# Performance work log

Measured on AMD Instinct MI355X. Metric: run time of the kernel, lower is better.

The kernel has to match this reference:

```python
"""Hybrid causal decoder trunk: 4 layers with Hymba-style parallel head groups.

Each layer: RMSNorm -> one combined input projection whose columns are split among
three token mixers (dilated sliding-window attention, MoBA block-sparse attention,
NSA native sparse attention) -> concatenation of all head outputs -> one output
projection -> residual add; then RMSNorm -> gated ConvFFN (causal depthwise conv,
width 3) -> residual add. One T5 relative-position bias table is shared by all layers.
A final RMSNorm is applied.

Inputs:  x (BATCH, SEQ, D_MODEL) float32 plus learned parameters (see setup_inputs).
Output:  (BATCH, SEQ, D_MODEL).
"""
import math
import jax, jax.numpy as jnp
from jax import lax

D_MODEL = 2048
BATCH = 2
SEQ = 8192
DEPTH = 4

HEAD_DIM = 64
Q_CHUNK = 128
A_CONFIGS = ((128, 1), (512, 4), (2048, 16))
N_A_GROUPS = len(A_CONFIGS)
A_HEADS_PER_GROUP = 4
A_HEADS = N_A_GROUPS * A_HEADS_PER_GROUP
A_BLOCK = 128
B_HEADS = 8
MOBA_BLOCK = 256
MOBA_TOPK = 3
C_KV_HEADS = 3
C_GROUP = 4
C_HEADS = C_KV_HEADS * C_GROUP
CMP_STRIDE = 16
CMP_LEN = 2 * CMP_STRIDE
CMP_HIDDEN = 128
SLC_BLOCK = 64
SLC_TOPN = 16
WIN = 512
FORCE_SCORE = 1e9
N_HEADS = A_HEADS + B_HEADS + C_HEADS
MIX_WIDTH = N_HEADS * HEAD_DIM
A_WIDTH = 3 * A_HEADS * HEAD_DIM
B_WIDTH = 3 * B_HEADS * HEAD_DIM
C_Q_WIDTH = C_HEADS * HEAD_DIM
C_KV_WIDTH = 6 * C_KV_HEADS * HEAD_DIM
C_GATE_WIDTH = 3 * C_HEADS
IN_WIDTH = A_WIDTH + B_WIDTH + C_Q_WIDTH + C_KV_WIDTH + C_GATE_WIDTH
D_FF = 5632
CONV_WIDTH = 3
N_BUCKETS = 32
T5_MAX_DIST = 2048
EPS = 1e-6
NEG = -1e30
Q_SCALE = HEAD_DIM ** -0.5


def rmsnorm(x, g):
    x32 = x.astype(jnp.float32)
    y = x32 * lax.rsqrt(jnp.mean(x32 * x32, axis=-1, keepdims=True) + EPS)
    return (y * g.astype(jnp.float32)).astype(x.dtype)


def t5_bucket(dist):
    """Causal T5 bucket of distance t - s (negative distances map to bucket 0; masked anyway)."""
    n = jnp.maximum(dist, 0)
    max_exact = N_BUCKETS // 2
    nf = jnp.maximum(n, 1).astype(jnp.float32)
    large = max_exact + (jnp.log(nf / max_exact) / math.log(T5_MAX_DIST / max_exact)
                         * (N_BUCKETS - max_exact)).astype(jnp.int32)
    large = jnp.minimum(large, N_BUCKETS - 1)
    return jnp.where(n < max_exact, n, large)


def masked_softmax(s, mask):
    """Softmax over the last axis in float32; returns probabilities and log-sum-exp."""
    s32 = jnp.where(mask, s.astype(jnp.float32), NEG)
    m = jnp.max(s32, axis=-1, keepdims=True)
    e = jnp.where(mask, jnp.exp(s32 - m), 0.0)
    den = jnp.sum(e, axis=-1, keepdims=True)
    p = e / jnp.maximum(den, 1e-30)
    lse = m[..., 0] + jnp.log(jnp.maximum(den[..., 0], 1e-30))
    return p, lse


def dilated_group(q, k, v, window, dilation, tbl):
    """q,k,v: (B,S,H,dh); query t attends t, t-d, ..., t-window. Keys gathered by stride
    (residue classes mod d), then banded blocks inside each class."""
    B, S, H, dh = q.shape
    L = S // dilation
    nq = -(-L // A_BLOCK)
    Lp = nq * A_BLOCK
    nback = window // dilation

    def to_class(t):
        t = t.reshape(B, L, dilation, H, dh).transpose(0, 2, 3, 1, 4)
        return jnp.pad(t, ((0, 0), (0, 0), (0, 0), (0, Lp - L), (0, 0)))

    def band(t):
        tp = jnp.pad(t, ((0, 0), (0, 0), (0, 0), (A_BLOCK, 0), (0, 0)))
        prev = tp[:, :, :, :Lp].reshape(B, dilation, H, nq, A_BLOCK, dh)
        cur = t.reshape(B, dilation, H, nq, A_BLOCK, dh)
        return jnp.concatenate([prev, cur], axis=4)

    qb = to_class(q).reshape(B, dilation, H, nq, A_BLOCK, dh)
    kb = band(to_class(k))
    vb = band(to_class(v))
    a = jnp.arange(A_BLOCK)[:, None]
    bk = jnp.arange(2 * A_BLOCK)[None, :]
    rel = a + A_BLOCK - bk
    key_idx = jnp.arange(nq)[:, None, None] * A_BLOCK - A_BLOCK + bk[None]
    mask = (rel >= 0)[None] & (rel <= nback)[None] & (key_idx >= 0)
    bias = tbl[:, t5_bucket(rel * dilation)]
    s = jnp.einsum('bdhnqe,bdhnke->bdhnqk', qb, kb) + bias[:, None]
    p, lse = masked_softmax(s, mask)
    o = jnp.einsum('bdhnqk,bdhnke->bdhnqe', p.astype(v.dtype), vb)
    o = o.reshape(B, dilation, H, Lp, dh)[:, :, :, :L].transpose(0, 3, 1, 2, 4).reshape(B, S, H, dh)
    lse = lse.reshape(B, dilation, H, Lp)[:, :, :, :L].transpose(0, 3, 1, 2).reshape(B, S, H)
    return o, lse


def dilated_mixer(pA, tbl_a):
    """pA: (B,S,groups,3,Hg,dh). Group outputs are weighted by their share of the softmax
    denominators (per head slot) and concatenated."""
    B, S = pA.shape[:2]
    outs, lses = [], []
    for g, (w, d) in enumerate(A_CONFIGS):
        o, lse = dilated_group(pA[:, :, g, 0] * Q_SCALE, pA[:, :, g, 1], pA[:, :, g, 2], w, d,
                               tbl_a[g * A_HEADS_PER_GROUP:(g + 1) * A_HEADS_PER_GROUP])
        outs.append(o)
        lses.append(lse)
    alpha = jax.nn.softmax(jnp.stack(lses, axis=2), axis=2)
    o = jnp.stack(outs, axis=2) * alpha[..., None].astype(outs[0].dtype)
    return o.reshape(B, S, A_HEADS * HEAD_DIM)


def moba_mixer(q, k, v, tbl):
    """q,k,v: (B,S,H,dh). Each query: top-3 fully-past blocks by q.mean(k_block) + own block."""
    B, S, H, dh = q.shape
    q, k, v = (t.transpose(0, 2, 1, 3) for t in (q, k, v))
    nb = -(-S // MOBA_BLOCK)
    Sp = nb * MOBA_BLOCK
    kp = jnp.pad(k, ((0, 0), (0, 0), (0, Sp - S), (0, 0)))
    vp = jnp.pad(v, ((0, 0), (0, 0), (0, Sp - S), (0, 0)))
    kb = kp.reshape(B, H, nb, MOBA_BLOCK, dh)
    vb = vp.reshape(B, H, nb, MOBA_BLOCK, dh)
    kmean = jnp.mean(kb.astype(jnp.float32), axis=3).astype(k.dtype)
    topk = min(MOBA_TOPK, nb)
    ar_b = jnp.arange(B)[:, None, None, None]
    ar_h = jnp.arange(H)[None, :, None, None]
    blk_off = jnp.arange(MOBA_BLOCK)

    def chunk(c):
        start = c * Q_CHUNK
        t = start + jnp.arange(Q_CHUNK)
        ob = start // MOBA_BLOCK
        qc = lax.dynamic_slice_in_dim(q, start, Q_CHUNK, axis=2)
        gate = jnp.einsum('bhqe,bhne->bhqn', qc, kmean).astype(jnp.float32)
        past = jnp.arange(nb) < ob
        gate = jnp.where(past, gate, NEG)
        _, idx = lax.top_k(gate, topk)
        sel_ok = idx < ob
        ks = kb[ar_b, ar_h, idx].reshape(B, H, Q_CHUNK, topk * MOBA_BLOCK, dh)
        vs = vb[ar_b, ar_h, idx].reshape(B, H, Q_CHUNK, topk * MOBA_BLOCK, dh)
        pos_s = (idx[..., None] * MOBA_BLOCK + blk_off).reshape(B, H, Q_CHUNK, topk * MOBA_BLOCK)
        mask_s = jnp.repeat(sel_ok, MOBA_BLOCK, axis=-1)
        ko = lax.dynamic_slice_in_dim(kp, ob * MOBA_BLOCK, MOBA_BLOCK, axis=2)
        vo = lax.dynamic_slice_in_dim(vp, ob * MOBA_BLOCK, MOBA_BLOCK, axis=2)
        pos_o = ob * MOBA_BLOCK + blk_off
        mask_o = jnp.broadcast_to(pos_o[None, :] <= t[:, None], (B, H, Q_CHUNK, MOBA_BLOCK))
        s_s = (jnp.einsum('bhqe,bhqke->bhqk', qc, ks)
               + tbl[ar_h, t5_bucket(t[None, None, :, None] - pos_s)])
        s_o = (jnp.einsum('bhqe,bhke->bhqk', qc, ko)
               + tbl[:, t5_bucket(t[:, None] - pos_o[None, :])][None])
        p, _ = masked_softmax(jnp.concatenate([s_s, s_o], -1), jnp.concatenate([mask_s, mask_o], -1))
        p = p.astype(v.dtype)
        n_sel = topk * MOBA_BLOCK
        return (jnp.einsum('bhqk,bhqke->bhqe', p[..., :n_sel], vs)
                + jnp.einsum('bhqk,bhke->bhqe', p[..., n_sel:], vo))

    outs = lax.map(chunk, jnp.arange(S // Q_CHUNK))
    return outs.transpose(1, 0, 3, 2, 4).reshape(B, S, H * dh)


def nsa_mixer(q, kvC, gates, cmp_w1, cmp_w2, cmp_pe, tbl):
    """q: (B,S,HC,dh); kvC: (B,S,6,KV,dh) = k/v of cmp, slc, win branches; gates: (B,S,HC,3)."""
    B, S, _, dh = q.shape
    KV, G = C_KV_HEADS, C_GROUP
    q = q.reshape(B, S, KV, G, dh).transpose(0, 2, 3, 1, 4)
    k_cmp, v_cmp, k_slc, v_slc, k_win, v_win = (kvC[:, :, i].transpose(0, 2, 1, 3) for i in range(6))
    gates = gates.reshape(B, S, KV, G, 3).transpose(0, 2, 3, 1, 4)
    n_cmp = S // CMP_STRIDE - 1
    n_slc = S // SLC_BLOCK
    n_sel = min(SLC_TOPN, n_slc)

    def compress(t, w1, w2, pe):
        sub = t.reshape(B, KV, S // CMP_STRIDE, CMP_STRIDE, dh)
        blocks = jnp.concatenate([sub[:, :, :-1], sub[:, :, 1:]], axis=3) + pe
        return jax.nn.gelu(blocks.reshape(B, KV, n_cmp, CMP_LEN * dh) @ w1) @ w2

    kc = compress(k_cmp, cmp_w1[0], cmp_w2[0], cmp_pe[0])
    vc = compress(v_cmp, cmp_w1[1], cmp_w2[1], cmp_pe[1])
    cmp_end = jnp.arange(n_cmp) * CMP_STRIDE + CMP_LEN - 1
    ci = jnp.arange(n_cmp)[:, None] * CMP_STRIDE
    sj = jnp.arange(n_slc)[None, :] * SLC_BLOCK
    overlap = ((ci < sj + SLC_BLOCK) & (ci + CMP_LEN > sj)).astype(jnp.float32)
    ksb = k_slc.reshape(B, KV, n_slc, SLC_BLOCK, dh)
    vsb = v_slc.reshape(B, KV, n_slc, SLC_BLOCK, dh)
    kwp = jnp.pad(k_win, ((0, 0), (0, 0), (WIN, 0), (0, 0)))
    vwp = jnp.pad(v_win, ((0, 0), (0, 0), (WIN, 0), (0, 0)))
    tbl_kgn = tbl.reshape(KV, G, N_BUCKETS)
    tbl_kng = tbl_kgn.transpose(0, 2, 1)
    ar_b = jnp.arange(B)[:, None, None, None]
    ar_kv = jnp.arange(KV)[None, :, None, None]
    slc_off = jnp.arange(SLC_BLOCK)
    jj = jnp.arange(n_slc)[None, :]

    def chunk(c):
        start = c * Q_CHUNK
        t = start + jnp.arange(Q_CHUNK)
        qc = lax.dynamic_slice_in_dim(q, start, Q_CHUNK, axis=3)
        s_c = jnp.einsum('bkgqe,bkne->bkgqn', qc, kc)
        p_c, _ = masked_softmax(s_c, cmp_end[None, :] <= t[:, None])
        o_c = jnp.einsum('bkgqn,bkne->bkgqe', p_c.astype(v_cmp.dtype), vc)
        imp = jnp.einsum('bkgqn,nj->bkqj', p_c, overlap)
        own = (t // SLC_BLOCK)[:, None]
        valid = jj <= own
        forced = (jj == 0) | (jj == own) | (jj == own - 1)
        score = jnp.where(valid, jnp.where(forced, FORCE_SCORE, imp), -1.0)
        _, idx = lax.top_k(score, n_sel)
        ks = ksb[ar_b, ar_kv, idx].reshape(B, KV, Q_CHUNK, n_sel * SLC_BLOCK, dh)
        vs = vsb[ar_b, ar_kv, idx].reshape(B, KV, Q_CHUNK, n_sel * SLC_BLOCK, dh)
        pos = (idx[..., None] * SLC_BLOCK + slc_off).reshape(B, KV, Q_CHUNK, n_sel * SLC_BLOCK)
        dist = t[None, None, :, None] - pos
        bias_s = tbl_kng[ar_kv, t5_bucket(dist)].transpose(0, 1, 4, 2, 3)
        s_s = jnp.einsum('bkgqe,bkqse->bkgqs', qc, ks) + bias_s
        p_s, _ = masked_softmax(s_s, (dist >= 0)[:, :, None])
        o_s = jnp.einsum('bkgqs,bkqse->bkgqe', p_s.astype(v_slc.dtype), vs)
        kw = lax.dynamic_slice_in_dim(kwp, start, Q_CHUNK + WIN, axis=2)
        vw = lax.dynamic_slice_in_dim(vwp, start, Q_CHUNK + WIN, axis=2)
        pos_w = start - WIN + jnp.arange(Q_CHUNK + WIN)
        dist_w = t[:, None] - pos_w[None, :]
        mask_w = (dist_w >= 0) & (dist_w < WIN) & (pos_w[None, :] >= 0)
        s_w = jnp.einsum('bkgqe,bkse->bkgqs', qc, kw) + tbl_kgn[:, :, t5_bucket(dist_w)]
        p_w, _ = masked_softmax(s_w, mask_w)
        o_w = jnp.einsum('bkgqs,bkse->bkgqe', p_w.astype(v_win.dtype), vw)
        g = lax.dynamic_slice_in_dim(gates, start, Q_CHUNK, axis=3).astype(o_c.dtype)
        return g[..., 0:1] * o_c + g[..., 1:2] * o_s + g[..., 2:3] * o_w

    outs = lax.map(chunk, jnp.arange(S // Q_CHUNK))
    return outs.transpose(1, 0, 4, 2, 3, 5).reshape(B, S, C_HEADS * dh)


def conv_ffn(h, w_up, conv_w, conv_b, w_down):
    S = h.shape[1]
    u = h @ w_up
    up = jnp.pad(u, ((0, 0), (CONV_WIDTH - 1, 0), (0, 0)))
    acc = conv_b
    for j in range(CONV_WIDTH):
        acc = acc + conv_w[j] * up[:, CONV_WIDTH - 1 - j:CONV_WIDTH - 1 - j + S]
    a, g = jnp.split(acc, 2, axis=-1)
    return (jax.nn.silu(g) * a) @ w_down


def setup_inputs(seed: int = 0) -> dict:
    key = jax.random.key(seed)
    ks = jax.random.split(key, 14)
    nrm = jax.random.normal
    f32 = jnp.float32
    return {
        "x": nrm(ks[0], (BATCH, SEQ, D_MODEL), f32),
        "rel_table": 0.5 * nrm(ks[1], (N_HEADS, N_BUCKETS), f32),
        "w_in": nrm(ks[2], (DEPTH, D_MODEL, IN_WIDTH), f32) * D_MODEL ** -0.5,
        "w_out": nrm(ks[3], (DEPTH, MIX_WIDTH, D_MODEL), f32) * MIX_WIDTH ** -0.5,
        "cmp_w1": nrm(ks[4], (DEPTH, 2, CMP_LEN * HEAD_DIM, CMP_HIDDEN), f32) * (CMP_LEN * HEAD_DIM) ** -0.5,
        "cmp_w2": nrm(ks[5], (DEPTH, 2, CMP_HIDDEN, HEAD_DIM), f32) * CMP_HIDDEN ** -0.5,
        "cmp_pe": 0.5 * nrm(ks[6], (DEPTH, 2, CMP_LEN, HEAD_DIM), f32),
        "norm_attn": 1.0 + 0.05 * nrm(ks[7], (DEPTH, D_MODEL), f32),
        "norm_mlp": 1.0 + 0.05 * nrm(ks[8], (DEPTH, D_MODEL), f32),
        "w_up": nrm(ks[9], (DEPTH, D_MODEL, 2 * D_FF), f32) * D_MODEL ** -0.5,
        "conv_w": nrm(ks[10], (DEPTH, CONV_WIDTH, 2 * D_FF), f32) * CONV_WIDTH ** -0.5,
        "conv_b": 0.02 * nrm(ks[11], (DEPTH, 2 * D_FF), f32),
        "w_down": nrm(ks[12], (DEPTH, D_FF, D_MODEL), f32) * D_FF ** -0.5,
        "norm_final": 1.0 + 0.05 * nrm(ks[13], (D_MODEL,), f32),
    }


def reference(x, rel_table, w_in, w_out, cmp_w1, cmp_w2, cmp_pe, norm_attn, norm_mlp,
              w_up, conv_w, conv_b, w_down, norm_final):
    B, S, _ = x.shape
    tbl_a = rel_table[:A_HEADS]
    tbl_b = rel_table[A_HEADS:A_HEADS + B_HEADS]
    tbl_c = rel_table[A_HEADS + B_HEADS:]
    for l in range(DEPTH):
        h = rmsnorm(x, norm_attn[l])
        proj = h @ w_in[l]
        pA = proj[..., :A_WIDTH].reshape(B, S, N_A_GROUPS, 3, A_HEADS_PER_GROUP, HEAD_DIM)
        pB = proj[..., A_WIDTH:A_WIDTH + B_WIDTH].reshape(B, S, 3, B_HEADS, HEAD_DIM)
        pC = proj[..., A_WIDTH + B_WIDTH:]
        o_a = dilated_mixer(pA, tbl_a)
        o_b = moba_mixer(pB[:, :, 0] * Q_SCALE, pB[:, :, 1], pB[:, :, 2], tbl_b)
        q_c = pC[..., :C_Q_WIDTH].reshape(B, S, C_HEADS, HEAD_DIM) * Q_SCALE
        kv_c = pC[..., C_Q_WIDTH:C_Q_WIDTH + C_KV_WIDTH].reshape(B, S, 6, C_KV_HEADS, HEAD_DIM)
        g_c = jax.nn.sigmoid(pC[..., C_Q_WIDTH + C_KV_WIDTH:].reshape(B, S, C_HEADS, 3))
        o_c = nsa_mixer(q_c, kv_c, g_c, cmp_w1[l], cmp_w2[l], cmp_pe[l], tbl_c)
        x = x + jnp.concatenate([o_a, o_b, o_c], axis=-1) @ w_out[l]
        h = rmsnorm(x, norm_mlp[l])
        x = x + conv_ffn(h, w_up[l], conv_w[l], conv_b[l], w_down[l])
    return rmsnorm(x, norm_final)
```

## Files before the change

kernel.hip:

```cpp
#include <hip/hip_runtime.h>
#include <hip/hip_cooperative_groups.h>
#include <cstdio>
#include <cstdint>
namespace cg = cooperative_groups;
namespace pg8 {
#define PG8_LAS __attribute__((address_space(3)))
typedef unsigned short bf16_t;
typedef short bf16x8 __attribute__((ext_vector_type(8)));
typedef float f32x4 __attribute__((ext_vector_type(4)));
typedef unsigned u32x4 __attribute__((ext_vector_type(4)));
constexpr int BM = 256, BK = 64, HALF = 128, HTB = HALF * BK * 2  , STAGE_BYTES = 8 * HTB, NXCD = 8, WGM = 8;

__host__ __device__ __forceinline__ int lds_byte(int r, int c) { const int st = (r >> 4) * 2 + (c >> 5), rr = r & 15, cc = c & 31, ob = rr * 64 + cc * 2; return st * 1024 + (ob ^ (((ob >> 9) & 1) << 5)); }
__host__ __device__ __forceinline__ void stage_rc(int b, int& R, int& C) { const int st = b / 1024, sb = b % 1024, swz = sb ^ (((sb >> 9) & 1) << 5); R = (st >> 1) * 16 + swz / 64; C = (st & 1) * 32 + (swz % 64) / 2; }
__host__ __device__ __forceinline__ int perm32(int rho) { const int n = rho >> 4, i = rho & 15; return 8 * (i >> 2) + 4 * n + (i & 3); }

struct Unit { int pm, pn; };
struct Gemm { const bf16_t* A; const bf16_t* Bt; int M, N, K; };

struct StaticOrder {
    int nM, nN, nwg, G, c;
    __host__ __device__ void init(int M, int N, int G_, int c_) { nM = M / BM; nN = N / BM; nwg = nM * nN; G = G_; c = c_; }
    __host__ __device__ bool next(int i, Unit& u) const {
        const long L = (long)i * G + c; if (L >= nwg) return false;
        int wgid = (int)L; { const int q = nwg / NXCD, r = nwg % NXCD, xcd = wgid % NXCD, off = wgid / NXCD; wgid = (xcd < r ? xcd * (q + 1) : r * (q + 1) + (xcd - r) * q) + off; }
        const int nig = WGM * nN, gid = wgid / nig, fm = gid * WGM, gsz = (nM - fm) < WGM ? (nM - fm) : WGM;
        u.pm = fm + ((wgid % nig) % gsz); u.pn = (wgid % nig) / gsz; return true;
    }
    __device__ __forceinline__ void a_ready(const Unit&) const {}
    __device__ __forceinline__ void done(const Unit&) const {}
};
typedef float f32x2 __attribute__((ext_vector_type(2)));
typedef __bf16 bf16x2_pk __attribute__((ext_vector_type(2)));
__device__ __forceinline__ unsigned cvt_pk_bf16(float lo, float hi) { f32x2 v = {lo, hi}; bf16x2_pk b = __builtin_convertvector(v, bf16x2_pk); return __builtin_bit_cast(unsigned, b); }
__device__ __forceinline__ float row_rstd(const float* ssp, int row) {
    const f32x4* p = (const f32x4*)(ssp + (size_t)row * 32); float s = 0.f;
#pragma unroll
    for (int i = 0; i < 8; ++i) { const f32x4 v = p[i]; s += (v[0] + v[1]) + (v[2] + v[3]); }
    return 1.0f / sqrtf(s * (1.0f / 2048.0f) + 1e-6f);
}
struct EpiScaleBf16 {
    static constexpr bool PERM = true, AFTER_DRAIN = false;
    bf16_t* O; int ldc; const float* ssp;
    __device__ __forceinline__ void operator()(const f32x4 (&acc)[2][2][4][2], const Unit& u, int wr, int wc, int fr, int fq) const {
        const int lane = fq * 16 + fr;
        const int rbase = u.pm * BM + wr * 64;
        f32x4 t[2][8];
#pragma unroll
        for (int j = 0; j < 2; ++j) { const int q = 2 * lane + j; const int row = rbase + (q >> 6) * HALF + (q & 63);
            const f32x4* p = (const f32x4*)(ssp + (size_t)row * 32);
#pragma unroll
            for (int i = 0; i < 8; ++i) t[j][i] = p[i]; }
        __builtin_amdgcn_sched_barrier(0);
        float rsv[2];
#pragma unroll
        for (int j = 0; j < 2; ++j) { float sm = 0.f;
#pragma unroll
            for (int i = 0; i < 8; ++i) sm += (t[j][i][0] + t[j][i][1]) + (t[j][i][2] + t[j][i][3]);
            rsv[j] = 1.0f / sqrtf(sm * (1.0f / 2048.0f) + 1e-6f); }
        const int row0 = rbase + fr; const int col0 = u.pn * BM + wc * 32 + 8 * fq;
#pragma unroll
        for (int ai = 0; ai < 2; ++ai)
#pragma unroll
            for (int m = 0; m < 4; ++m) { const int q = ai * 64 + m * 16 + fr; const float v0 = __shfl(rsv[0], q >> 1), v1 = __shfl(rsv[1], q >> 1); const float rs = (q & 1) ? v1 : v0;
                bf16_t* rowp = O + (size_t)(row0 + ai * HALF + m * 16) * ldc + col0;
#pragma unroll
                for (int bj = 0; bj < 2; ++bj) { const f32x4 v0_ = acc[ai][bj][m][0] * rs, v1_ = acc[ai][bj][m][1] * rs; u32x4 w;
                    w.x = cvt_pk_bf16(v0_[0], v0_[1]); w.y = cvt_pk_bf16(v0_[2], v0_[3]); w.z = cvt_pk_bf16(v1_[0], v1_[1]); w.w = cvt_pk_bf16(v1_[2], v1_[3]);
                    *(u32x4*)(rowp + bj * HALF) = w; } }
    }
};
struct EpiResid {
    static constexpr bool PERM = false, AFTER_DRAIN = false;
    const float* base; float* X; bf16_t* XB; float* ssp;
    __device__ __forceinline__ void operator()(const f32x4 (&acc)[2][2][4][2], const Unit& u, int wr, int wc, int fr, int fq) const {
        typedef unsigned u32x2v __attribute__((ext_vector_type(2)));
        const int row0 = u.pm * BM + wr * 64 + fr; const int col0 = u.pn * BM + wc * 32 + 4 * fq;
#pragma unroll
        for (int ai = 0; ai < 2; ++ai) {
            f32x4 bs[4][2][2];
#pragma unroll
            for (int m = 0; m < 4; ++m)
#pragma unroll
                for (int bj = 0; bj < 2; ++bj)
#pragma unroll
                    for (int n = 0; n < 2; ++n) bs[m][bj][n] = *(const f32x4*)(base + (size_t)(row0 + ai * HALF + m * 16) * 2048 + col0 + bj * HALF + n * 16);
            __builtin_amdgcn_sched_barrier(0);
#pragma unroll
            for (int m = 0; m < 4; ++m) { const int row = row0 + ai * HALF + m * 16; const size_t off = (size_t)row * 2048 + col0; float ss = 0.f;
#pragma unroll
                for (int bj = 0; bj < 2; ++bj)
#pragma unroll
                    for (int n = 0; n < 2; ++n) { const size_t o2 = off + bj * HALF + n * 16; const f32x4 v = bs[m][bj][n] + acc[ai][bj][m][n];
                        *(f32x4*)(X + o2) = v; u32x2v w; w.x = cvt_pk_bf16(v[0], v[1]); w.y = cvt_pk_bf16(v[2], v[3]); *(u32x2v*)(XB + o2) = w;
                        ss += (v[0] * v[0] + v[1] * v[1]) + (v[2] * v[2] + v[3] * v[3]); }
                ss += __shfl_xor(ss, 16); ss += __shfl_xor(ss, 32);
                if (fq == 0) ssp[(size_t)row * 32 + u.pn * 4 + wc] = ss; }
            asm volatile("" ::: "memory");
        }
    }
};
template <class Epi, class Sched, bool ALIGN_EPI = false, bool SP2 = false>
__device__ __forceinline__ void gemm_phase(PG8_LAS unsigned char* lds, const Gemm g, const Sched& S, const Epi& E, const int wid_in) {
    int lane_; asm volatile("v_mbcnt_lo_u32_b32 %0, -1, 0\n\tv_mbcnt_hi_u32_b32 %0, -1, %0" : "=v"(lane_)); const int wid = wid_in, lane = lane_, tid = wid * 64 + lane, wr = wid >> 2, wc = wid & 3, fr = lane & 15, fq = lane >> 4;
    const int K = g.K, nt = K / BK;
    unsigned voffA[2], voffB[2];
#pragma unroll
    for (int i = 0; i < 2; ++i) { int R, C; stage_rc(tid * 16 + i * 8192, R, C); const int Rb = Epi::PERM ? ((R & ~31) + perm32(R & 31)) : R;
        voffA[i] = (unsigned)(R * K + C) * 2u; voffB[i] = (unsigned)(Rb * K + C) * 2u; }
    const size_t kstep = (size_t)(BK * 2);
    const size_t hstep = (size_t)HALF * K * 2;
    const size_t tstep = 2 * hstep;
    const unsigned ldsw = (unsigned)wid * 1024u;
    const int aoff = lds_byte(wr * 64 + fr, fq * 8), boff = lds_byte(wc * 32 + fr, fq * 8);
#define PG8_SA(b, h) (((b) * 2 + (h)) * HTB)
#define PG8_SB(b, h) ((4 + (b) * 2 + (h)) * HTB)
#define PG8_STAGE(bufoff, gbase, voff) do { _Pragma("unroll") for (int _i = 0; _i < 2; ++_i) \
        __builtin_amdgcn_global_load_lds((const unsigned*)((const char*)(gbase) + (voff)[_i]), (PG8_LAS unsigned*)(lds + (bufoff) + ldsw + _i * 8192), 16, 0, 0); } while (0)
#define PG8_LDA(dst, b, h) do { _Pragma("unroll") for (int m = 0; m < 4; ++m) _Pragma("unroll") for (int k = 0; k < 2; ++k) dst[m][k] = *(const PG8_LAS bf16x8*)(lds + PG8_SA(b, h) + aoff + m * 2048 + k * 1024); } while (0)
#define PG8_LDB(dst, b, h) do { _Pragma("unroll") for (int n = 0; n < 2; ++n) _Pragma("unroll") for (int k = 0; k < 2; ++k) dst[n][k] = *(const PG8_LAS bf16x8*)(lds + PG8_SB(b, h) + boff + n * 2048 + k * 1024); } while (0)
#define PG8_MMA(ai, bj, At, Bt) do { __builtin_amdgcn_s_setprio(1); _Pragma("unroll") for (int m = 0; m < 4; ++m) _Pragma("unroll") for (int n = 0; n < 2; ++n) _Pragma("unroll") for (int k = 0; k < 2; ++k) \
        acc[ai][bj][m][n] = __builtin_amdgcn_mfma_f32_16x16x32_bf16(Bt[n][k], At[m][k], acc[ai][bj][m][n], 0, 0, 0); __builtin_amdgcn_s_setprio(0); } while (0)
#define PG8_WAIT_V(n) asm volatile("s_waitcnt vmcnt(" #n ")" ::: "memory")
#define PG8_WAIT_L(n) asm volatile("s_waitcnt lgkmcnt(" #n ")" ::: "memory")
#define PG8_BAR __builtin_amdgcn_s_barrier()
#define PG8_SCHED __builtin_amdgcn_sched_barrier(0)
    Unit cur, nxt; int ui = 0;
    if (!S.next(0, cur)) return;
    f32x4 acc[2][2][4][2];
#pragma unroll
    for (int a = 0; a < 2; ++a)
#pragma unroll
        for (int b = 0; b < 2; ++b)
#pragma unroll
            for (int m = 0; m < 4; ++m)
#pragma unroll
                for (int n = 0; n < 2; ++n) acc[a][b][m][n] = (f32x4){0.f, 0.f, 0.f, 0.f};
    bf16x8 At[4][2], B0[2][2], B1[2][2];
    const char* cA = (const char*)g.A + (size_t)cur.pm * tstep; const char* cB = (const char*)g.Bt + (size_t)cur.pn * tstep;
    S.a_ready(cur);
    if constexpr (SP2) {
        PG8_STAGE(PG8_SB(0, 0), cB, voffB); PG8_STAGE(PG8_SB(0, 1), cB + hstep, voffB); PG8_STAGE(PG8_SA(0, 0), cA, voffA); PG8_STAGE(PG8_SA(0, 1), cA + hstep, voffA);
        if (wr == 1) PG8_BAR;
        PG8_WAIT_V(2); PG8_BAR;
        PG8_STAGE(PG8_SB(1, 0), cB + kstep, voffB); PG8_STAGE(PG8_SA(1, 0), cA + kstep, voffA); PG8_STAGE(PG8_SB(1, 1), cB + hstep + kstep, voffB);
        PG8_WAIT_V(6); PG8_BAR;
    } else {
        PG8_STAGE(PG8_SB(0, 0), cB, voffB); PG8_STAGE(PG8_SA(0, 0), cA, voffA); PG8_STAGE(PG8_SB(0, 1), cB + hstep, voffB); PG8_STAGE(PG8_SA(0, 1), cA + hstep, voffA);
        if (wr == 1) PG8_BAR;
        PG8_WAIT_V(4); PG8_BAR;
        PG8_STAGE(PG8_SB(1, 0), cB + kstep, voffB); PG8_STAGE(PG8_SA(1, 0), cA + kstep, voffA); PG8_STAGE(PG8_SB(1, 1), cB + hstep + kstep, voffB);
        PG8_WAIT_V(6); PG8_BAR;
    }
    for (;;) {
        const bool has_next = S.next(ui + 1, nxt);
        const char* nA = has_next ? (const char*)g.A + (size_t)nxt.pm * tstep : cA; const char* nB = has_next ? (const char*)g.Bt + (size_t)nxt.pn * tstep : cB;
        for (int t = 0; t < nt; t += 2) {
            const bool last = (t == nt - 2);
            const char* a1 = cA + (size_t)(t + 1) * kstep;
            const char* a2 = last ? nA : cA + (size_t)(t + 2) * kstep; const char* b2 = last ? nB : cB + (size_t)(t + 2) * kstep;
            const char* a3 = a2 + kstep; const char* b3 = b2 + kstep;
            if (last && has_next) S.a_ready(nxt);
            if constexpr (SP2) {
            PG8_LDB(B0, 0, 0); PG8_LDB(B1, 0, 1); PG8_SCHED; PG8_LDA(At, 0, 0); PG8_STAGE(PG8_SA(1, 1), a1 + hstep, voffA);
            PG8_WAIT_V(8); PG8_WAIT_L(0); PG8_BAR; PG8_MMA(0, 0, At, B0); PG8_MMA(0, 1, At, B1); PG8_BAR; PG8_SCHED;
            PG8_LDA(At, 0, 1); PG8_STAGE(PG8_SB(0, 0), b2, voffB); PG8_STAGE(PG8_SB(0, 1), b2 + hstep, voffB); PG8_STAGE(PG8_SA(0, 0), a2, voffA);
            PG8_WAIT_V(8); PG8_WAIT_L(0); PG8_BAR; PG8_MMA(1, 0, At, B0); PG8_MMA(1, 1, At, B1); PG8_BAR; PG8_SCHED;
            PG8_LDB(B0, 1, 0); PG8_LDB(B1, 1, 1); PG8_SCHED; PG8_LDA(At, 1, 0); PG8_STAGE(PG8_SA(0, 1), a2 + hstep, voffA);
            PG8_WAIT_V(8); PG8_WAIT_L(0); PG8_BAR; PG8_MMA(0, 0, At, B0); PG8_MMA(0, 1, At, B1); PG8_BAR; PG8_SCHED;
            PG8_LDA(At, 1, 1); PG8_STAGE(PG8_SB(1, 0), b3, voffB); PG8_STAGE(PG8_SB(1, 1), b3 + hstep, voffB); PG8_STAGE(PG8_SA(1, 0), a3, voffA);
            PG8_WAIT_V(8); PG8_WAIT_L(0); PG8_BAR; PG8_MMA(1, 0, At, B0); PG8_MMA(1, 1, At, B1); PG8_BAR; PG8_SCHED;
            } else {
            PG8_LDB(B0, 0, 0); PG8_SCHED; PG8_LDA(At, 0, 0); PG8_STAGE(PG8_SA(1, 1), a1 + hstep, voffA);
            PG8_WAIT_L(8); PG8_BAR; PG8_WAIT_L(0); PG8_MMA(0, 0, At, B0); PG8_BAR; PG8_SCHED;
            PG8_LDB(B1, 0, 1); PG8_STAGE(PG8_SB(0, 0), b2, voffB);
            PG8_BAR; PG8_WAIT_L(0); PG8_MMA(0, 1, At, B1); PG8_BAR;
            PG8_LDA(At, 0, 1); PG8_STAGE(PG8_SA(0, 0), a2, voffA);
            PG8_BAR; PG8_WAIT_L(0); PG8_MMA(1, 0, At, B0); PG8_BAR; PG8_SCHED;
            PG8_STAGE(PG8_SB(0, 1), b2 + hstep, voffB);
            PG8_WAIT_V(6); PG8_BAR; PG8_MMA(1, 1, At, B1); PG8_BAR;
            PG8_LDB(B0, 1, 0); PG8_SCHED; PG8_LDA(At, 1, 0); PG8_STAGE(PG8_SA(0, 1), a2 + hstep, voffA);
            PG8_WAIT_L(8); PG8_BAR; PG8_WAIT_L(0); PG8_MMA(0, 0, At, B0); PG8_BAR; PG8_SCHED;
            PG8_LDB(B1, 1, 1); PG8_STAGE(PG8_SB(1, 0), b3, voffB);
            PG8_BAR; PG8_WAIT_L(0); PG8_MMA(0, 1, At, B1); PG8_BAR;
            PG8_LDA(At, 1, 1); PG8_STAGE(PG8_SA(1, 0), a3, voffA);
            PG8_BAR; PG8_WAIT_L(0); PG8_MMA(1, 0, At, B0); PG8_BAR; PG8_SCHED;
            PG8_STAGE(PG8_SB(1, 1), b3 + hstep, voffB);
            PG8_WAIT_V(6); PG8_BAR; PG8_MMA(1, 1, At, B1); PG8_BAR;
            }
        }
        if constexpr (ALIGN_EPI) { if (wr == 0) PG8_BAR; }
        if constexpr (!Epi::AFTER_DRAIN) { E(acc, cur, wr, wc, fr, fq); S.done(cur); }
        if (!has_next) break;
#pragma unroll
        for (int a = 0; a < 2; ++a)
#pragma unroll
            for (int b = 0; b < 2; ++b)
#pragma unroll
                for (int m = 0; m < 4; ++m)
#pragma unroll
                    for (int n = 0; n < 2; ++n) acc[a][b][m][n] = (f32x4){0.f, 0.f, 0.f, 0.f};
        cur = nxt; cA = nA; cB = nB; ++ui;
        if constexpr (ALIGN_EPI) { if (wr == 1) PG8_BAR; }
    }
    PG8_WAIT_V(0);
    if constexpr (!ALIGN_EPI) { if (wr == 0) PG8_BAR; }
    PG8_BAR;
    if constexpr (Epi::AFTER_DRAIN) { E.fused(acc, cur, wr, wc, fr, fq, lds, wid, lane); S.done(cur); }
#undef PG8_SA
#undef PG8_SB
#undef PG8_STAGE
#undef PG8_LDA
#undef PG8_LDB
#undef PG8_MMA
#undef PG8_WAIT_V
#undef PG8_WAIT_L
#undef PG8_BAR
#undef PG8_SCHED
}
}

#define GAS __attribute__((address_space(1)))
#define LAS __attribute__((address_space(3)))
typedef unsigned short bf16_t;
typedef short bf16x8 __attribute__((ext_vector_type(8)));
typedef float f32x4 __attribute__((ext_vector_type(4)));
typedef unsigned u32x4 __attribute__((ext_vector_type(4)));
typedef unsigned u32x2 __attribute__((ext_vector_type(2)));
typedef short s16x4 __attribute__((ext_vector_type(4)));

constexpr int BATCH = 2, SEQ = 8192, DM = 2048, DEPTH = 4, MROWS = BATCH * SEQ;
constexpr int INW = 5796, INP = 5888, DFF = 5632, UPW = 2 * DFF;
constexpr int A_OFF = 0, B_OFF = 2304, CQ_OFF = 3840, CKV_OFF = 4608, CG_OFF = 5760;
constexpr int LUTN = 1536;
constexpr float LOG2E = 1.4426950408889634f, LN2 = 0.6931471805599453f;
constexpr int NTHREADS = 512, NWAVES = 8;

constexpr size_t al256(size_t x) { return (x + 255) & ~(size_t)255; }
constexpr size_t WS_CTL = 0, CTL_BYTES = 1u << 20;
constexpr size_t SZ_WIN = (size_t)INP * DM * 2, SZ_WOUT = (size_t)DM * DM * 2, SZ_WUP = (size_t)UPW * DM * 2, SZ_WDN = (size_t)DM * DFF * 2;
constexpr size_t WS_WIN = CTL_BYTES;
constexpr size_t WS_WOUT = WS_WIN + DEPTH * SZ_WIN;
constexpr size_t WS_WUP = WS_WOUT + DEPTH * SZ_WOUT;
constexpr size_t WS_WDN = WS_WUP + DEPTH * SZ_WUP;
constexpr size_t WS_W1T = WS_WDN + DEPTH * SZ_WDN;
constexpr size_t WS_W2T = WS_W1T + (size_t)DEPTH * 2 * 128 * 2048 * 2;
constexpr size_t WS_CPE = WS_W2T + (size_t)DEPTH * 2 * 64 * 128 * 2;
constexpr size_t WS_GLUT = al256(WS_CPE + (size_t)DEPTH * 2 * 128 * 4);
constexpr size_t WS_X = al256(WS_GLUT + (size_t)32 * LUTN * 4);
constexpr size_t WS_XB = WS_X + (size_t)MROWS * DM * 4;
constexpr size_t WS_SSP = WS_XB + (size_t)MROWS * DM * 2;
constexpr size_t WS_R1 = WS_SSP + (size_t)MROWS * 32 * 4;
constexpr size_t WS_PROJ = WS_R1;
constexpr size_t WS_O = WS_R1 + (size_t)MROWS * INP * 2;
constexpr size_t WS_U = WS_R1;
constexpr size_t SZ_R1 = (size_t)MROWS * UPW * 2;
static_assert((size_t)MROWS * INP * 2 + (size_t)MROWS * DM * 2 <= SZ_R1, "overlay");
constexpr size_t WS_ACT = WS_R1 + SZ_R1;
constexpr size_t WS_TOT = WS_ACT + (size_t)MROWS * DFF * 2;
constexpr size_t WS_LSE = WS_TOT + (size_t)MROWS * 768 * 4;
constexpr size_t WS_KC = WS_LSE + (size_t)MROWS * 12 * 4;
constexpr size_t WS_VC = WS_KC + (size_t)BATCH * 3 * 512 * 64 * 2;
constexpr size_t WS_KMEAN = WS_VC + (size_t)BATCH * 3 * 512 * 64 * 2;
constexpr size_t WS_END = WS_KMEAN + (size_t)BATCH * 8 * 32 * 64 * 4;

constexpr int KP = 160;
constexpr int TILE_B = 64 * KP;
constexpr int L_K0 = 0, L_V0 = TILE_B, L_K1 = 2 * TILE_B, L_V1 = 3 * TILE_B;
constexpr int L_LUT = 4 * TILE_B;
constexpr int L_IMP = L_LUT + 4 * LUTN * 4;
constexpr int L_SEL = L_IMP + 65536;
constexpr int L_TL = L_SEL + 2048;
constexpr int L_MISC = L_TL + 2048;
constexpr int L_WUN = L_MISC + 64;
constexpr int LDS_BYTES = 147456;
static_assert(L_MISC + 256 <= LDS_BYTES, "lds map");

struct Params {
    const float* x; const float* rel; const float* w_in; const float* w_out; const float* cmp_w1; const float* cmp_w2; const float* cmp_pe;
    const float* norm_attn; const float* norm_mlp; const float* w_up; const float* conv_w; const float* conv_b; const float* w_down; const float* norm_final;
    float* out; unsigned char* ws;
};

typedef float f32x2_t __attribute__((ext_vector_type(2))); typedef __bf16 bf16x2_t __attribute__((ext_vector_type(2)));
__device__ __forceinline__ unsigned cvtpk(float lo, float hi) { f32x2_t v = {lo, hi}; bf16x2_t b = __builtin_convertvector(v, bf16x2_t); return __builtin_bit_cast(unsigned, b); }
__device__ __forceinline__ float bf2f(unsigned short b) { return __uint_as_float(((unsigned)b) << 16); }
__device__ __forceinline__ float bflo(unsigned w) { return __uint_as_float(w << 16); }
__device__ __forceinline__ float bfhi(unsigned w) { return __uint_as_float(w & 0xffff0000u); }
__device__ __forceinline__ float fexp2(float x) { return __builtin_amdgcn_exp2f(x); }
__device__ __forceinline__ int lane_id_opaque() { int l_; asm volatile("v_mbcnt_lo_u32_b32 %0, -1, 0\n\tv_mbcnt_hi_u32_b32 %0, -1, %0" : "=v"(l_)); return l_; }
#define LDS_BARRIER() do { asm volatile("s_waitcnt lgkmcnt(0)" ::: "memory"); __builtin_amdgcn_s_barrier(); asm volatile("" ::: "memory"); } while (0)
__device__ __forceinline__ void lds_wait() { asm volatile("s_waitcnt lgkmcnt(0)" ::: "memory"); }
__device__ __forceinline__ s16x4 tr_read(const LAS unsigned char* p) { return __builtin_bit_cast(s16x4, __builtin_amdgcn_ds_read_tr16_b64_v4i16((LAS s16x4*)p)); }
__device__ __forceinline__ f32x4 mfma16(bf16x8 a, bf16x8 b, f32x4 c) { return __builtin_amdgcn_mfma_f32_16x16x32_bf16(a, b, c, 0, 0, 0); }

__device__ __forceinline__ int t5_bucket(int n) {
    if (n < 16) return n < 0 ? 0 : n;
    int b = 16;
    b += n >= 22; b += n >= 30; b += n >= 40; b += n >= 54; b += n >= 73; b += n >= 99; b += n >= 134; b += n >= 182;
    b += n >= 246; b += n >= 332; b += n >= 450; b += n >= 609; b += n >= 825; b += n >= 1117; b += n >= 1513;
    return b;
}
__device__ __forceinline__ bool is_qcol(int n) { return (n < 2304) ? ((n % 768) < 256) : ((n < 2816) || (n >= 3840 && n < 4608)); }

template <int MODE>
__device__ __forceinline__ void p0_item(const float* W, int K, int Nsrc, bf16_t* WT, const float* kscale, LAS float* scr, int kb, int nb, int lane) {
    const int k0 = 64 * kb, n0 = 32 * nb;
    const int nd = n0 + (lane & 31);
    int sc = nd; float cs = 1.f; bool ok = true;
    if (MODE == 0) { ok = nd < INW; if (is_qcol(nd)) cs = 0.125f; }
    if (MODE == 2) { const int pn = nd >> 8, r = nd & 255; sc = (r >= 128 ? DFF : 0) + 128 * pn + (r & 127); }
    float wv[32], kv_[32];
    const float* wp_ = W + (size_t)(k0 + (lane >> 5)) * Nsrc + (ok ? sc : 0);
#pragma unroll
    for (int i = 0; i < 32; ++i) { wv[i] = wp_[(size_t)(2 * i) * Nsrc]; kv_[i] = (MODE != 1) ? kscale[k0 + 2 * i + (lane >> 5)] : 1.f; }
    __builtin_amdgcn_sched_barrier(0);
#pragma unroll
    for (int i = 0; i < 32; ++i) { const int kk = 2 * i + (lane >> 5); scr[kk * 33 + (lane & 31)] = ok ? wv[i] * cs * kv_[i] : 0.f; }
    lds_wait();
    const int c = lane & 7;
#pragma unroll
    for (int j = 0; j < 4; ++j) { const int n = (lane >> 3) + 8 * j; const LAS float* s = scr + (8 * c) * 33 + n;
        u32x4 o; o.x = cvtpk(s[0 * 33], s[1 * 33]); o.y = cvtpk(s[2 * 33], s[3 * 33]); o.z = cvtpk(s[4 * 33], s[5 * 33]); o.w = cvtpk(s[6 * 33], s[7 * 33]);
        *(u32x4*)(WT + (size_t)(n0 + n) * K + k0 + 8 * c) = o; }
    lds_wait();
}

__device__ __forceinline__ void p0_prologue(const Params& P, LAS unsigned char* lds, int tid, int lane, int wave) {
    unsigned char* ws = P.ws;
    LAS float* scr = (LAS float*)(lds + wave * 16384);
    const int G = gridDim.x, gw = blockIdx.x * NWAVES + wave, NGW = G * NWAVES;
    constexpr int I_IN = 32 * (INP / 32), I_OUT = 32 * 64, I_UP = 32 * (UPW / 32), I_DN = (DFF / 64) * 64, I_W1 = 2 * 32 * 4, I_W2 = 2 * 2 * 2;
    constexpr int I_LAYER = I_IN + I_OUT + I_UP + I_DN + I_W1 + I_W2;
    for (int it = gw; it < DEPTH * I_LAYER; it += NGW) {
        const int l = it / I_LAYER; int r = it % I_LAYER;
        if (r < I_IN) { p0_item<0>(P.w_in + (size_t)l * DM * INW, DM, INW, (bf16_t*)(ws + WS_WIN + l * SZ_WIN), P.norm_attn + l * DM, scr, r / (INP / 32), r % (INP / 32), lane); continue; } r -= I_IN;
        if (r < I_OUT) { p0_item<1>(P.w_out + (size_t)l * DM * DM, DM, DM, (bf16_t*)(ws + WS_WOUT + l * SZ_WOUT), nullptr, scr, r / 64, r % 64, lane); continue; } r -= I_OUT;
        if (r < I_UP) { p0_item<2>(P.w_up + (size_t)l * DM * UPW, DM, UPW, (bf16_t*)(ws + WS_WUP + l * SZ_WUP), P.norm_mlp + l * DM, scr, r / (UPW / 32), r % (UPW / 32), lane); continue; } r -= I_UP;
        if (r < I_DN) { p0_item<1>(P.w_down + (size_t)l * DFF * DM, DFF, DM, (bf16_t*)(ws + WS_WDN + l * SZ_WDN), nullptr, scr, r / 64, r % 64, lane); continue; } r -= I_DN;
        if (r < I_W1) { const int i = r / 128, rr = r % 128; p0_item<1>(P.cmp_w1 + (size_t)(l * 2 + i) * 2048 * 128, 2048, 128, (bf16_t*)(ws + WS_W1T) + (size_t)(l * 2 + i) * 128 * 2048, nullptr, scr, rr / 4, rr % 4, lane); continue; } r -= I_W1;
        { const int i = r / 4, rr = r % 4; p0_item<1>(P.cmp_w2 + (size_t)(l * 2 + i) * 128 * 64, 128, 64, (bf16_t*)(ws + WS_W2T) + (size_t)(l * 2 + i) * 64 * 128, nullptr, scr, rr / 2, rr % 2, lane); }
    }
    for (int m = gw; m < MROWS; m += NGW) {
        const f32x4* xr = (const f32x4*)(P.x + (size_t)m * DM) + lane; float s = 0.f;
        u32x2* ob = (u32x2*)((bf16_t*)(ws + WS_XB) + (size_t)m * DM) + lane;
#pragma unroll
        for (int j = 0; j < 8; ++j) { const f32x4 v = xr[64 * j]; s += (v[0] * v[0] + v[1] * v[1]) + (v[2] * v[2] + v[3] * v[3]); u32x2 w; w.x = cvtpk(v[0], v[1]); w.y = cvtpk(v[2], v[3]); ob[64 * j] = w; }
#pragma unroll
        for (int o = 1; o < 64; o <<= 1) s += __shfl_xor(s, o);
        if (lane < 32) ((float*)(ws + WS_SSP))[(size_t)m * 32 + lane] = (lane == 0) ? s : 0.f;
    }
    for (int i = blockIdx.x * NTHREADS + tid; i < 32 * LUTN; i += G * NTHREADS) { const int h = i / LUTN, n = i % LUTN; ((float*)(ws + WS_GLUT))[i] = P.rel[h * 32 + t5_bucket(n)] * LOG2E; }
    if (blockIdx.x < DEPTH * 2) {
        __syncthreads();
        const int li = blockIdx.x, kp = tid >> 7, hid = tid & 127; const float* pe = P.cmp_pe + (size_t)li * 2048; const float* w1 = P.cmp_w1 + (size_t)li * 2048 * 128;
        float s = 0.f;
#pragma unroll 8
        for (int k = kp * 512; k < kp * 512 + 512; ++k) s += pe[k] * w1[(size_t)k * 128 + hid];
        LAS float* red = (LAS float*)lds; red[tid] = s; __syncthreads();
        if (tid < 128) ((float*)(ws + WS_CPE))[li * 128 + tid] = (red[tid] + red[tid + 128]) + (red[tid + 256] + red[tid + 384]);
        __syncthreads();
    }
}

struct Src { const bf16_t* kb; const bf16_t* vb; int stride; int dil; int roff; };

template <int QG, int MODE>
__device__ __forceinline__ void flash_tile(LAS unsigned char* lds, const int buf, const int k0, const int tag, const int dil, const bf16x8 (&qf)[QG][2], f32x4 (&o)[QG][4], float (&m)[QG], float (&l)[QG],
                                           const int qc, const int qcw_min, const int qcw_max, const int maxrel, const LAS unsigned* selp, const LAS unsigned* wunp,
                                           const float (&invl)[QG], LAS float* impw, const bool imp_acc, const LAS float* lut, float& carryB, const int lane) {
    const int g = lane >> 4, i16 = lane & 15;
    bool skip = (k0 > qcw_max) || (maxrel != 0x7fffffff && k0 + 63 < qcw_min - maxrel);
    if (tag >= 0) { const unsigned w = (unsigned)__builtin_amdgcn_readfirstlane((int)wunp[tag >> 5]); if (!((w >> (tag & 31)) & 1u)) skip = true; }
    if (MODE & 4) skip = false;
    if (!skip) {
        const LAS unsigned char* Ks = lds + (buf ? L_K1 : L_K0);
        const LAS unsigned char* Vs = lds + (buf ? L_V1 : L_V0);
        bool allowed = true;
        if (tag >= 0) { const unsigned w = selp[tag >> 5]; allowed = ((w >> (tag & 31)) & 1u) != 0u; }
        float impA[4] = {0.f, 0.f, 0.f, 0.f}, impB[4] = {0.f, 0.f, 0.f, 0.f};
        const int dl_ = qcw_min - (k0 + 63), dh_ = qcw_max - k0;
        bool uni = (k0 >= 0) && (dl_ >= 0) && (maxrel == 0x7fffffff || dh_ <= maxrel);
        if (MODE & 1) uni = uni && (dl_ * dil >= 1513);
        const unsigned uni_di = (unsigned)(dl_ * dil) < (unsigned)(LUTN - 1) ? (unsigned)(dl_ * dil) : (unsigned)(LUTN - 1);
#pragma unroll
        for (int qg = 0; qg < QG; ++qg) {
            bf16x8 kf[4][2];
#pragma unroll
            for (int kt = 0; kt < 4; ++kt)
#pragma unroll
                for (int ks = 0; ks < 2; ++ks) kf[kt][ks] = *(const LAS bf16x8*)(Ks + (16 * kt + i16) * KP + ks * 64 + g * 16);
            __builtin_amdgcn_sched_barrier(0);
            f32x4 s[4];
#pragma unroll
            for (int kt = 0; kt < 4; ++kt) { s[kt] = (f32x4){0.f, 0.f, 0.f, 0.f};
#pragma unroll
                for (int ks = 0; ks < 2; ++ks) s[kt] = mfma16(kf[kt][ks], qf[qg][ks], s[kt]); }
            bf16x8 vfr[4][2];
            if (!(MODE & 2)) {
#pragma unroll
                for (int dt = 0; dt < 4; ++dt)
#pragma unroll
                    for (int s2 = 0; s2 < 2; ++s2) { const LAS unsigned char* vp = Vs + (32 * s2 + 4 * g + (i16 >> 2)) * KP + (16 * dt + 4 * (i16 & 3)) * 2;
                        const s16x4 lo = tr_read(vp), hi = tr_read(vp + 16 * KP);
                        vfr[dt][s2] = (bf16x8){lo[0], lo[1], lo[2], lo[3], hi[0], hi[1], hi[2], hi[3]}; }
            }
            __builtin_amdgcn_sched_barrier(0);
            float mx = -INFINITY;
            if (uni) {
                float lb = 0.f;
                if (MODE & 1) lb = lut[qg * LUTN + uni_di];
                const float lanebias = allowed ? lb : -INFINITY;
#pragma unroll
                for (int kt = 0; kt < 4; ++kt)
#pragma unroll
                    for (int r = 0; r < 4; ++r) { const float sc = __builtin_fmaf(s[kt][r], LOG2E, lanebias); s[kt][r] = sc; mx = fmaxf(mx, sc); }
            } else {
                float bv[4][4];
#pragma unroll
                for (int kt = 0; kt < 4; ++kt)
#pragma unroll
                    for (int r = 0; r < 4; ++r) { bv[kt][r] = 0.f;
                        if (MODE & 1) { const int rel = qc - (k0 + 16 * kt + 4 * g + r); unsigned di = (unsigned)(rel * dil); di = di < (unsigned)(LUTN - 1) ? di : (unsigned)(LUTN - 1); bv[kt][r] = lut[qg * LUTN + di]; } }
                if (MODE & 1) __builtin_amdgcn_sched_barrier(0);
#pragma unroll
                for (int kt = 0; kt < 4; ++kt)
#pragma unroll
                    for (int r = 0; r < 4; ++r) { const int kc = k0 + 16 * kt + 4 * g + r; const int rel = qc - kc;
                        const bool ok = allowed && ((unsigned)rel <= (unsigned)maxrel) && (kc >= 0);
                        float sc = __builtin_fmaf(s[kt][r], LOG2E, bv[kt][r]);
                        sc = ok ? sc : -INFINITY; s[kt][r] = sc; mx = fmaxf(mx, sc); }
            }
            mx = fmaxf(mx, __shfl_xor(mx, 16)); mx = fmaxf(mx, __shfl_xor(mx, 32));
            const float mnew = fmaxf(m[qg], mx); const float alpha = fexp2(m[qg] - mnew); m[qg] = mnew;
            float rs = 0.f;
#pragma unroll
            for (int kt = 0; kt < 4; ++kt)
#pragma unroll
                for (int r = 0; r < 4; ++r) { const float p = fexp2(s[kt][r] - mnew); s[kt][r] = p; rs += p; }
            rs += __shfl_xor(rs, 16); rs += __shfl_xor(rs, 32);
            l[qg] = l[qg] * alpha + rs;
            if (MODE & 4) {
#pragma unroll
                for (int kt = 0; kt < 4; ++kt) { impA[kt] += ((s[kt][0] + s[kt][1]) + (s[kt][2] + s[kt][3])) * invl[qg]; impB[kt] += s[kt][3] * invl[qg]; }
            }
            if (!(MODE & 2)) {
#pragma unroll
                for (int dt = 0; dt < 4; ++dt) o[qg][dt] = o[qg][dt] * alpha;
                bf16x8 pf[2];
#pragma unroll
                for (int s2 = 0; s2 < 2; ++s2) { u32x4 w; w.x = cvtpk(s[2 * s2][0], s[2 * s2][1]); w.y = cvtpk(s[2 * s2][2], s[2 * s2][3]); w.z = cvtpk(s[2 * s2 + 1][0], s[2 * s2 + 1][1]); w.w = cvtpk(s[2 * s2 + 1][2], s[2 * s2 + 1][3]);
                    pf[s2] = __builtin_bit_cast(bf16x8, w); }
#pragma unroll
                for (int dt = 0; dt < 4; ++dt)
#pragma unroll
                    for (int s2 = 0; s2 < 2; ++s2) o[qg][dt] = mfma16(vfr[dt][s2], pf[s2], o[qg][dt]);
            }
            if (QG > 1) asm volatile("" ::: "memory");
        }
        if (MODE & 4) {
            const int srcl = (lane + 48) & 63;
#pragma unroll
            for (int kt = 0; kt < 4; ++kt) { const float pb = (kt == 0) ? carryB : impB[kt == 0 ? 0 : kt - 1];
                const float x0 = __shfl(pb, srcl), x1 = __shfl(impB[kt], srcl); const float add = (g == 0) ? x0 : x1;
                const int J = 4 * ((k0 >> 4) + kt) + g; const float prevv = imp_acc ? impw[i16 * 128 + J] : 0.f; impw[i16 * 128 + J] = prevv + impA[kt] + add; }
            carryB = impB[3];
        }
    }
}

template <int QG, int MODE>
__device__ __forceinline__ void flash_run(LAS unsigned char* lds, const Src S, const int ntiles, const bf16x8 (&qf)[QG][2], f32x4 (&o)[QG][4], float (&m)[QG], float (&l)[QG],
                                          const int qc, const int qcw_min, const int qcw_max, const int maxrel, const LAS unsigned* selp, const LAS unsigned* wunp,
                                          const float (&invl)[QG], LAS float* impw, const bool imp_acc, const int lutslot, const int lane, const int tid) {
    const LAS int* tl = (const LAS int*)(lds + L_TL);
    const LAS float* lut = (const LAS float*)(lds + L_LUT) + lutslot * LUTN;
    const int srow = tid >> 3, sch = tid & 7;
    u32x4 kr0 = {0, 0, 0, 0}, vr0 = {0, 0, 0, 0}, kr1 = {0, 0, 0, 0}, vr1 = {0, 0, 0, 0};
    float carryB = 0.f;
#define FL_ISSUE(i, KR, VR) do { int c_ = __builtin_amdgcn_readfirstlane(tl[2 * (i)]) + srow; c_ = c_ < 0 ? 0 : c_; const size_t off_ = (size_t)(c_ * S.dil + S.roff) * S.stride + sch * 8; \
        KR = *(const u32x4*)(S.kb + off_); if (!(MODE & 2)) VR = *(const u32x4*)(S.vb + off_); } while (0)
#define FL_COMMIT(b, KR, VR) do { *(LAS u32x4*)(lds + ((b) ? L_K1 : L_K0) + srow * KP + sch * 16) = KR; if (!(MODE & 2)) *(LAS u32x4*)(lds + ((b) ? L_V1 : L_V0) + srow * KP + sch * 16) = VR; } while (0)
#define FL_TILE(i, b) flash_tile<QG, MODE>(lds, b, __builtin_amdgcn_readfirstlane(tl[2 * (i)]), __builtin_amdgcn_readfirstlane(tl[2 * (i) + 1]), S.dil, qf, o, m, l, qc, qcw_min, qcw_max, maxrel, selp, wunp, invl, impw, imp_acc, lut, carryB, lane)
    LDS_BARRIER();
    if (ntiles > 0) { FL_ISSUE(0, kr0, vr0); if (ntiles > 1) FL_ISSUE(1, kr1, vr1); FL_COMMIT(0, kr0, vr0); }
    LDS_BARRIER();
    for (int i = 0; i < ntiles; i += 2) {
        if (i + 2 < ntiles) FL_ISSUE(i + 2, kr0, vr0);
        FL_TILE(i, 0);
        if (i + 1 < ntiles) FL_COMMIT(1, kr1, vr1);
        LDS_BARRIER();
        if (i + 1 >= ntiles) break;
        if (i + 3 < ntiles) FL_ISSUE(i + 3, kr1, vr1);
        FL_TILE(i + 1, 1);
        if (i + 2 < ntiles) FL_COMMIT(0, kr0, vr0);
        LDS_BARRIER();
    }
#undef FL_ISSUE
#undef FL_COMMIT
#undef FL_TILE
}

template <int QG> __device__ __forceinline__ void flash_init(f32x4 (&o)[QG][4], float (&m)[QG], float (&l)[QG]) {
#pragma unroll
    for (int q = 0; q < QG; ++q) { m[q] = -1e30f; l[q] = 0.f;
#pragma unroll
        for (int d = 0; d < 4; ++d) o[q][d] = (f32x4){0.f, 0.f, 0.f, 0.f}; }
}
template <int NH>
__device__ __forceinline__ void load_lut(LAS unsigned char* lds, const float* glut, int head0, int tid) {
    LAS float* lut = (LAS float*)(lds + L_LUT); const float* src = glut + (size_t)head0 * LUTN;
    float v[NH * 3];
#pragma unroll
    for (int i = 0; i < NH * 3; ++i) v[i] = src[tid + NTHREADS * i];
    __builtin_amdgcn_sched_barrier(0);
#pragma unroll
    for (int i = 0; i < NH * 3; ++i) lut[tid + NTHREADS * i] = v[i];
}
__device__ __forceinline__ int next_unit(unsigned* ctr, LAS unsigned char* lds, int tid) {
    LAS int* slot = (LAS int*)(lds + L_MISC);
    __syncthreads();
    if (tid == 0) *slot = (int)atomicAdd(ctr, 1u);
    __syncthreads();
    return *slot;
}

__device__ __forceinline__ void unit_mixA(const Params& P, LAS unsigned char* lds, int uid, int tid, int lane, int wave) {
    unsigned char* ws = P.ws; const bf16_t* proj = (const bf16_t*)(ws + WS_PROJ);
    const int b = uid / 768; int rem = uid % 768; const int gi = rem / 256; rem %= 256; const int hs = rem / 64, idx = rem % 64;
    const int d = gi == 0 ? 1 : (gi == 1 ? 4 : 16); const int rc = idx % d, nb = idx / d;
    const int g = lane >> 4, i16 = lane & 15;
    load_lut<1>(lds, (const float*)(ws + WS_GLUT), gi * 4 + hs, tid);
    const int ntiles = nb == 0 ? 2 : 4;
    if (tid < 4) { LAS int* tl = (LAS int*)(lds + L_TL); const int i = tid + (nb == 0 ? 2 : 0); if (i < 4) { tl[2 * tid] = nb * 128 - 128 + 64 * i; tl[2 * tid + 1] = -1; } }
    const int qi = nb * 128 + 16 * wave + i16; const int tok = qi * d + rc; const size_t row = (size_t)b * SEQ + tok;
    const int colq = A_OFF + gi * 768 + hs * 64;
    bf16x8 qf[1][2];
#pragma unroll
    for (int ks = 0; ks < 2; ++ks) qf[0][ks] = *(const bf16x8*)(proj + row * INP + colq + ks * 32 + g * 8);
    f32x4 o[1][4]; float m[1], l[1]; flash_init<1>(o, m, l);
    const float il[1] = {0.f};
    Src S{proj + (size_t)b * SEQ * INP + colq + 256, proj + (size_t)b * SEQ * INP + colq + 512, INP, d, rc};
    flash_run<1, 1>(lds, S, ntiles, qf, o, m, l, qi, nb * 128 + 16 * wave, nb * 128 + 16 * wave + 15, 128, nullptr, nullptr, il, nullptr, false, 0, lane, tid);
    const float inv = l[0] > 0.f ? 1.f / l[0] : 0.f;
    bf16_t* O = (bf16_t*)(ws + WS_O) + row * 2048 + gi * 256 + hs * 64;
#pragma unroll
    for (int dt = 0; dt < 4; ++dt) { u32x2 w; w.x = cvtpk(o[0][dt][0] * inv, o[0][dt][1] * inv); w.y = cvtpk(o[0][dt][2] * inv, o[0][dt][3] * inv); *(u32x2*)(O + 16 * dt + 4 * g) = w; }
    if (g == 0) ((float*)(ws + WS_LSE))[row * 12 + gi * 4 + hs] = (m[0] + __log2f(fmaxf(l[0], 1e-30f))) * LN2;
}

__device__ __forceinline__ void unit_moba(const Params& P, LAS unsigned char* lds, int b, int h, int c, int tid, int lane, int wave) {
    unsigned char* ws = P.ws; const bf16_t* proj = (const bf16_t*)(ws + WS_PROJ);
    const int g = lane >> 4, i16 = lane & 15;
    const int t0 = c * 128, ob = t0 >> 8;
    load_lut<1>(lds, (const float*)(ws + WS_GLUT), 12 + h, tid);
    LAS float* km = (LAS float*)(lds + L_IMP);
    { const float* src = (const float*)(ws + WS_KMEAN) + (size_t)(b * 8 + h) * 2048; float kv4[4];
#pragma unroll
      for (int i = 0; i < 4; ++i) kv4[i] = src[tid + NTHREADS * i];
      __builtin_amdgcn_sched_barrier(0);
#pragma unroll
      for (int i = 0; i < 4; ++i) km[tid + NTHREADS * i] = kv4[i]; }
    LAS unsigned* misc = (LAS unsigned*)(lds + L_MISC);
    if (tid == 0) misc[1] = 0u;
    __syncthreads();
    const int tok = t0 + 16 * wave + i16; const size_t row = (size_t)b * SEQ + tok;
    const int colq = B_OFF + h * 64;
    bf16x8 qf[1][2];
#pragma unroll
    for (int ks = 0; ks < 2; ++ks) qf[0][ks] = *(const bf16x8*)(proj + row * INP + colq + ks * 32 + g * 8);
    unsigned sel = 0u;
    if (ob > 0) {
        float gt[8];
#pragma unroll
        for (int k = 0; k < 8; ++k) gt[k] = 0.f;
#pragma unroll 1
        for (int dc = 0; dc < 8; ++dc) { const u32x4 qw = *(const u32x4*)(proj + row * INP + colq + dc * 8);
            const float q0 = bflo(qw.x), q1 = bfhi(qw.x), q2 = bflo(qw.y), q3 = bfhi(qw.y), q4 = bflo(qw.z), q5 = bfhi(qw.z), q6 = bflo(qw.w), q7 = bfhi(qw.w);
#pragma unroll
            for (int k = 0; k < 8; ++k) { const LAS f32x4* kr = (const LAS f32x4*)(km + (8 * g + k) * 64 + dc * 8); const f32x4 a = kr[0], bq = kr[1];
                gt[k] += (q0 * a[0] + q1 * a[1]) + (q2 * a[2] + q3 * a[3]) + (q4 * bq[0] + q5 * bq[1]) + (q6 * bq[2] + q7 * bq[3]); } }
#pragma unroll
        for (int k = 0; k < 8; ++k) if (8 * g + k >= ob) gt[k] = -INFINITY;
#pragma unroll
        for (int it = 0; it < 3; ++it) {
            float best = -INFINITY; int bi = 99;
#pragma unroll
            for (int k = 0; k < 8; ++k) if (gt[k] > best) { best = gt[k]; bi = 8 * g + k; }
#pragma unroll
            for (int off = 16; off <= 32; off <<= 1) { const float ob_ = __shfl_xor(best, off); const int oi = __shfl_xor(bi, off); if (ob_ > best || (ob_ == best && oi < bi)) { best = ob_; bi = oi; } }
            if (bi < 32) { sel |= 1u << bi;
#pragma unroll
                for (int k = 0; k < 8; ++k) if (8 * g + k == bi) gt[k] = -INFINITY; }
        }
    }
    unsigned wu = sel;
#pragma unroll
    for (int off = 1; off < 16; off <<= 1) wu |= (unsigned)__shfl_xor((int)wu, off);
    wu = (unsigned)__builtin_amdgcn_readfirstlane((int)wu);
    LAS unsigned* selS = (LAS unsigned*)(lds + L_SEL); LAS unsigned* wunS = (LAS unsigned*)(lds + L_WUN) + wave * 4;
    if (g == 0) selS[(16 * wave + i16) * 4] = sel;
    if (lane == 0) wunS[0] = wu;
    __syncthreads();
    unsigned um = 0u;
#pragma unroll
    for (int w8 = 0; w8 < 8; ++w8) um |= ((const LAS unsigned*)(lds + L_WUN))[w8 * 4];
    if (tid == 0) { LAS int* tl = (LAS int*)(lds + L_TL); int n = 0;
        for (int blk = 0; blk < ob; ++blk) if ((um >> blk) & 1u) for (int s4 = 0; s4 < 4; ++s4) { tl[2 * n] = blk * 256 + 64 * s4; tl[2 * n + 1] = blk; ++n; }
        for (int k0 = ob * 256; k0 < t0 + 128; k0 += 64) { tl[2 * n] = k0; tl[2 * n + 1] = -1; ++n; }
        misc[2] = (unsigned)n; }
    __syncthreads();
    const int ntiles = (int)misc[2];
    f32x4 o[1][4]; float m[1], l[1]; flash_init<1>(o, m, l);
    const float il[1] = {0.f};
    Src S{proj + (size_t)b * SEQ * INP + colq + 512, proj + (size_t)b * SEQ * INP + colq + 1024, INP, 1, 0};
    flash_run<1, 1>(lds, S, ntiles, qf, o, m, l, tok, t0 + 16 * wave, t0 + 16 * wave + 15, 0x7fffffff, selS + (16 * wave + i16) * 4, wunS, il, nullptr, false, 0, lane, tid);
    const float inv = l[0] > 0.f ? 1.f / l[0] : 0.f;
    bf16_t* O = (bf16_t*)(ws + WS_O) + row * 2048 + 768 + h * 64;
#pragma unroll
    for (int dt = 0; dt < 4; ++dt) { u32x2 w; w.x = cvtpk(o[0][dt][0] * inv, o[0][dt][1] * inv); w.y = cvtpk(o[0][dt][2] * inv, o[0][dt][3] * inv); *(u32x2*)(O + 16 * dt + 4 * g) = w; }
}

__device__ __forceinline__ float sigmoidf_(float x) { return 1.f / (1.f + __expf(-x)); }
__device__ __forceinline__ void unit_nsa(const Params& P, LAS unsigned char* lds, int b, int kv, int c, int tid, int lane, int wave) {
    unsigned char* ws = P.ws; const bf16_t* proj = (const bf16_t*)(ws + WS_PROJ);
    const int g = lane >> 4, i16 = lane & 15;
    const int t0 = c * 128;
    const int tok = t0 + 16 * wave + i16; const size_t row = (size_t)b * SEQ + tok;
    load_lut<4>(lds, (const float*)(ws + WS_GLUT), 20 + kv * 4, tid);
    LAS int* tl = (LAS int*)(lds + L_TL);
    LAS unsigned* misc = (LAS unsigned*)(lds + L_MISC);
    LAS unsigned* selS = (LAS unsigned*)(lds + L_SEL);
    LAS float* impw = (LAS float*)(lds + L_IMP) + wave * 2048;
    const int ntc = ((t0 + 96) >> 4) / 64 + 1;
    if (tid < ntc) { tl[2 * tid] = 64 * tid; tl[2 * tid + 1] = -1; }
    if (tid < 4) misc[4 + tid] = 0u;
    LAS unsigned* wunS = (LAS unsigned*)(lds + L_WUN) + wave * 4;
    float* tot = (float*)(ws + WS_TOT) + row * 768 + (kv * 4) * 64;
    const bf16_t* gatep = proj + row * INP + CG_OFF + (kv * 4) * 3;
    const int qcc = (tok - 31) >> 4;
    const int qcw0 = (t0 + 16 * wave - 31) >> 4, qcw1 = (t0 + 16 * wave + 15 - 31) >> 4;
#pragma unroll 1
    for (int hp = 0; hp < 2; ++hp) {
        bf16x8 qf[2][2];
#pragma unroll
        for (int q = 0; q < 2; ++q)
#pragma unroll
            for (int ks = 0; ks < 2; ++ks) qf[q][ks] = *(const bf16x8*)(proj + row * INP + CQ_OFF + (kv * 4 + hp * 2 + q) * 64 + ks * 32 + g * 8);
        f32x4 o[2][4]; float m[2], l[2]; flash_init<2>(o, m, l);
        float il[2] = {0.f, 0.f};
#ifdef NSA_CMP_FAKEKV
        Src S{proj + (size_t)b * SEQ * INP + CKV_OFF + 4 * 192 + kv * 64, proj + (size_t)b * SEQ * INP + CKV_OFF + 5 * 192 + kv * 64, INP, 1, 0};
#else
        Src S{(const bf16_t*)(ws + WS_KC) + (size_t)(b * 3 + kv) * 512 * 64, (const bf16_t*)(ws + WS_VC) + (size_t)(b * 3 + kv) * 512 * 64, 64, 1, 0};
#endif
#ifdef NSA_CMP_SINGLE
        flash_run<2, 0>(lds, S, ntc, qf, o, m, l, qcc, qcw0, qcw1, 0x7fffffff, nullptr, nullptr, il, nullptr, false, 0, lane, tid);
#pragma unroll
        for (int q = 0; q < 2; ++q) il[q] = l[q] > 0.f ? 1.f / l[q] : 0.f;
        (void)impw;
#elif !defined(NSA_NO_CMP)
        flash_run<2, 2>(lds, S, ntc, qf, o, m, l, qcc, qcw0, qcw1, 0x7fffffff, nullptr, nullptr, il, nullptr, false, 0, lane, tid);
#pragma unroll
        for (int q = 0; q < 2; ++q) { il[q] = l[q] > 0.f ? 1.f / l[q] : 0.f; l[q] = 0.f; }
        flash_run<2, 4>(lds, S, ntc, qf, o, m, l, qcc, qcw0, qcw1, 0x7fffffff, nullptr, nullptr, il, impw, hp != 0, 0, lane, tid);
#else
        (void)S; (void)impw;
#endif
#pragma unroll
        for (int q = 0; q < 2; ++q) { const float gt = sigmoidf_(bf2f(gatep[(hp * 2 + q) * 3 + 0])); const float sc = il[q] * gt;
#pragma unroll
            for (int dt = 0; dt < 4; ++dt) *(f32x4*)(tot + (hp * 2 + q) * 64 + 16 * dt + 4 * g) = o[q][dt] * sc; }
    }
#ifndef NSA_NO_TOPK
    lds_wait();
    unsigned wun0 = 0u, wun1 = 0u, wun2 = 0u, wun3 = 0u;
#pragma unroll 1
    for (int q = 0; q < 16; ++q) {
        const int t = t0 + 16 * wave + q, own = t >> 6;
        const int ncand = own - 2 > 0 ? own - 2 : 0; const int nforced = own >= 2 ? 3 : own + 1; const int K = 16 - nforced;
        const int j0 = lane, j1 = lane + 64;
        const bool c0 = (j0 >= 1) && (j0 <= own - 2), c1 = (j1 <= own - 2);
        const unsigned k0 = c0 ? (__float_as_uint(impw[q * 128 + j0]) + 1u) : 0u, k1 = c1 ? (__float_as_uint(impw[q * 128 + j1]) + 1u) : 0u;
        bool s0 = c0, s1 = c1;
        if (ncand > K) {
            unsigned T = 0u;
            for (int bit = 31; bit >= 0; --bit) { const unsigned Tn = T | (1u << bit);
                const int cnt = __popcll(__ballot(k0 >= Tn)) + __popcll(__ballot(k1 >= Tn)); if (cnt >= K) T = Tn; }
            const bool g0 = k0 > T, g1 = k1 > T; const int ng = __popcll(__ballot(g0)) + __popcll(__ballot(g1)); const int need = K - ng;
            const unsigned long long e0 = __ballot(k0 == T), e1 = __ballot(k1 == T); const unsigned long long lt = (1ull << lane) - 1ull;
            const int r0 = __popcll(e0 & lt), r1 = __popcll(e0) + __popcll(e1 & lt);
            s0 = g0 || (k0 == T && r0 < need); s1 = g1 || (k1 == T && r1 < need);
        }
        s0 = s0 || (j0 == 0) || (j0 == own) || (j0 == own - 1); s1 = s1 || (j1 == own) || (j1 == own - 1);
        const unsigned long long m0 = __ballot(s0), m1 = __ballot(s1);
        const unsigned w0 = (unsigned)m0, w1 = (unsigned)(m0 >> 32), w2 = (unsigned)m1, w3 = (unsigned)(m1 >> 32);
        if (lane == 0) { selS[(16 * wave + q) * 4 + 0] = w0; selS[(16 * wave + q) * 4 + 1] = w1; selS[(16 * wave + q) * 4 + 2] = w2; selS[(16 * wave + q) * 4 + 3] = w3; }
        wun0 |= w0; wun1 |= w1; wun2 |= w2; wun3 |= w3;
    }
    if (lane == 0) { wunS[0] = wun0; wunS[1] = wun1; wunS[2] = wun2; wunS[3] = wun3; }
    __syncthreads();
    if (tid < 4) { unsigned u_ = 0u; for (int w8 = 0; w8 < 8; ++w8) u_ |= ((const LAS unsigned*)(lds + L_WUN))[w8 * 4 + tid]; misc[4 + tid] = u_; }
    __syncthreads();
    const LAS unsigned* selp = selS + (16 * wave + i16) * 4;
    const int ownmax = (t0 + 127) >> 6;
    if (tid == 0) { int n = 0; for (int j = 0; j <= ownmax; ++j) if ((misc[4 + (j >> 5)] >> (j & 31)) & 1u) { tl[2 * n] = 64 * j; tl[2 * n + 1] = j; ++n; } misc[2] = (unsigned)n; }
    __syncthreads();
    const int nts = (int)misc[2];
#else
    const int ownmax = (t0 + 127) >> 6; const int nts = 0; const LAS unsigned* selp = nullptr; (void)selS; (void)wunS;
#endif
    const int kfirst = t0 - 512 > 0 ? t0 - 512 : 0; const int ntw = (t0 + 128 - kfirst) / 64;
#pragma unroll 1
    for (int hp = 0; hp < 2; ++hp) {
        bf16x8 qf[2][2];
#pragma unroll
        for (int q = 0; q < 2; ++q)
#pragma unroll
            for (int ks = 0; ks < 2; ++ks) qf[q][ks] = *(const bf16x8*)(proj + row * INP + CQ_OFF + (kv * 4 + hp * 2 + q) * 64 + ks * 32 + g * 8);
        f32x4 o[2][4]; float m[2], l[2];
        const float il[2] = {0.f, 0.f};
        __syncthreads();
        if (tid == 0) { int n = 0; for (int j = 0; j <= ownmax; ++j) if ((misc[4 + (j >> 5)] >> (j & 31)) & 1u) { tl[2 * n] = 64 * j; tl[2 * n + 1] = j; ++n; } }
#ifndef NSA_NO_SLC
        { flash_init<2>(o, m, l);
          Src S{proj + (size_t)b * SEQ * INP + CKV_OFF + 2 * 192 + kv * 64, proj + (size_t)b * SEQ * INP + CKV_OFF + 3 * 192 + kv * 64, INP, 1, 0};
          flash_run<2, 1>(lds, S, nts, qf, o, m, l, tok, t0 + 16 * wave, t0 + 16 * wave + 15, 0x7fffffff, selp, wunS, il, nullptr, false, hp * 2, lane, tid);
#pragma unroll
          for (int q = 0; q < 2; ++q) { const float gt = sigmoidf_(bf2f(gatep[(hp * 2 + q) * 3 + 1])); const float sc = (l[q] > 0.f ? 1.f / l[q] : 0.f) * gt;
#pragma unroll
              for (int dt = 0; dt < 4; ++dt) { float* tp = tot + (hp * 2 + q) * 64 + 16 * dt + 4 * g; *(f32x4*)tp = *(const f32x4*)tp + o[q][dt] * sc; } }
        }
#endif
        if (tid < ntw) { tl[2 * tid] = kfirst + 64 * tid; tl[2 * tid + 1] = -1; }
        { flash_init<2>(o, m, l);
          Src S{proj + (size_t)b * SEQ * INP + CKV_OFF + 4 * 192 + kv * 64, proj + (size_t)b * SEQ * INP + CKV_OFF + 5 * 192 + kv * 64, INP, 1, 0};
#ifndef NSA_NO_WIN
          flash_run<2, 1>(lds, S, ntw, qf, o, m, l, tok, t0 + 16 * wave, t0 + 16 * wave + 15, 511, nullptr, nullptr, il, nullptr, false, hp * 2, lane, tid);
#else
          (void)S;
#endif
          bf16_t* O = (bf16_t*)(ws + WS_O) + row * 2048 + 1280 + (kv * 4) * 64;
#pragma unroll
          for (int q = 0; q < 2; ++q) { const float gt = sigmoidf_(bf2f(gatep[(hp * 2 + q) * 3 + 2])); const float sc = (l[q] > 0.f ? 1.f / l[q] : 0.f) * gt;
#pragma unroll
              for (int dt = 0; dt < 4; ++dt) { const f32x4 v = *(const f32x4*)(tot + (hp * 2 + q) * 64 + 16 * dt + 4 * g) + o[q][dt] * sc;
                  u32x2 w; w.x = cvtpk(v[0], v[1]); w.y = cvtpk(v[2], v[3]); *(u32x2*)(O + (hp * 2 + q) * 64 + 16 * dt + 4 * g) = w; } }
        }
    }
}

__device__ __forceinline__ float gelu_tanh(float x) { const float u = 0.7978845608028654f * (x + 0.044715f * x * x * x); const float e = __expf(2.f * u); const float th = 1.f - 2.f / (1.f + e); return 0.5f * x * (1.f + th); }
__device__ __forceinline__ void item_compress(const Params& P, int layer, int it, int lane) {
    unsigned char* ws = P.ws; const bf16_t* proj = (const bf16_t*)(ws + WS_PROJ);
    const int nt = it & 31; int r = it >> 5; const int which = r & 1; r >>= 1; const int kv = r % 3, b = r / 3;
    const int g = lane >> 4, i16 = lane & 15;
    int n = 16 * nt + i16; const int nld = n > 510 ? 510 : n;
    const bf16_t* w1t = (const bf16_t*)(ws + WS_W1T) + (size_t)(layer * 2 + which) * 128 * 2048;
    const bf16_t* w2t = (const bf16_t*)(ws + WS_W2T) + (size_t)(layer * 2 + which) * 64 * 128;
    const float* cpe = (const float*)(ws + WS_CPE) + (layer * 2 + which) * 128;
    const bf16_t* src = proj + ((size_t)b * SEQ + 16 * nld) * INP + CKV_OFF + which * 192 + kv * 64 + 8 * g;
    f32x4 acc[8];
#pragma unroll
    for (int h = 0; h < 8; ++h) acc[h] = (f32x4){0.f, 0.f, 0.f, 0.f};
    const bf16_t* w1l = w1t + (size_t)i16 * 2048 + 8 * g;
#pragma unroll 1
    for (int ks = 0; ks < 64; ks += 2) {
        bf16x8 bq[2], af[2][8];
#pragma unroll
        for (int u = 0; u < 2; ++u) { bq[u] = *(const bf16x8*)(src + (size_t)(ks >> 1) * INP + u * 32);
#pragma unroll
            for (int h = 0; h < 8; ++h) af[u][h] = *(const bf16x8*)(w1l + (size_t)(16 * h) * 2048 + 32 * (ks + u)); }
        __builtin_amdgcn_sched_barrier(0);
#pragma unroll
        for (int u = 0; u < 2; ++u)
#pragma unroll
            for (int h = 0; h < 8; ++h) acc[h] = mfma16(af[u][h], bq[u], acc[h]);
    }
    bf16x8 pf[4];
#pragma unroll
    for (int s = 0; s < 4; ++s) { float hv[8];
#pragma unroll
        for (int r2 = 0; r2 < 4; ++r2) { hv[r2] = gelu_tanh(acc[2 * s][r2] + cpe[32 * s + 4 * g + r2]); hv[4 + r2] = gelu_tanh(acc[2 * s + 1][r2] + cpe[32 * s + 16 + 4 * g + r2]); }
        u32x4 w; w.x = cvtpk(hv[0], hv[1]); w.y = cvtpk(hv[2], hv[3]); w.z = cvtpk(hv[4], hv[5]); w.w = cvtpk(hv[6], hv[7]); pf[s] = __builtin_bit_cast(bf16x8, w); }
    bf16_t* dst = (bf16_t*)(ws + (which ? WS_VC : WS_KC)) + ((size_t)(b * 3 + kv) * 512 + n) * 64;
#pragma unroll
    for (int et = 0; et < 4; ++et) { f32x4 oc = {0.f, 0.f, 0.f, 0.f};
#pragma unroll
        for (int s = 0; s < 4; ++s) { const bf16_t* wp = w2t + (size_t)(16 * et + i16) * 128 + 32 * s + 4 * g; const u32x2 lo = *(const u32x2*)wp, hi = *(const u32x2*)(wp + 16);
            u32x4 w; w.x = lo.x; w.y = lo.y; w.z = hi.x; w.w = hi.y; oc = mfma16(__builtin_bit_cast(bf16x8, w), pf[s], oc); }
#ifdef PROBE_CLAMP
#pragma unroll
        for (int r2 = 0; r2 < 4; ++r2) oc[r2] = fminf(fmaxf(oc[r2], -100.f), 100.f);
#endif
        u32x2 w; w.x = cvtpk(oc[0], oc[1]); w.y = cvtpk(oc[2], oc[3]); *(u32x2*)(dst + 16 * et + 4 * g) = w; }
}
__device__ __forceinline__ void item_kmean(const Params& P, int it, int lane) {
    unsigned char* ws = P.ws; const bf16_t* proj = (const bf16_t*)(ws + WS_PROJ);
    const int blk = it & 31, h = (it >> 5) & 7, b = it >> 8;
    const bf16_t* src = proj + ((size_t)b * SEQ + blk * 256) * INP + B_OFF + 512 + h * 64 + lane;
    float s = 0.f;
#pragma unroll 8
    for (int r = 0; r < 256; ++r) s += bf2f(src[(size_t)r * INP]);
    ((float*)(ws + WS_KMEAN))[(size_t)it * 64 + lane] = s * (1.f / 256.f);
}
__device__ __forceinline__ void item_combineA(const Params& P, int row, int lane) {
    unsigned char* ws = P.ws; const float* lse = (const float*)(ws + WS_LSE) + (size_t)row * 12; bf16_t* O = (bf16_t*)(ws + WS_O) + (size_t)row * 2048;
#pragma unroll
    for (int k = 0; k < 3; ++k) { const int chunk = lane + 64 * k; const int col = 4 * chunk; const int gi = col >> 8, hs = (col >> 6) & 3;
        const float a0 = lse[hs], a1 = lse[4 + hs], a2 = lse[8 + hs]; const float mx = fmaxf(a0, fmaxf(a1, a2));
        const float e0 = __expf(a0 - mx), e1 = __expf(a1 - mx), e2 = __expf(a2 - mx); const float al = (gi == 0 ? e0 : (gi == 1 ? e1 : e2)) / (e0 + e1 + e2);
        const u32x2 w = *(const u32x2*)(O + col); u32x2 r; r.x = cvtpk(bflo(w.x) * al, bfhi(w.x) * al); r.y = cvtpk(bflo(w.y) * al, bfhi(w.y) * al); *(u32x2*)(O + col) = r; }
}

__device__ __forceinline__ void phase_conv(const Params& P, int layer, int tid) {
    unsigned char* ws = P.ws; const bf16_t* U = (const bf16_t*)(ws + WS_U); bf16_t* ACT = (bf16_t*)(ws + WS_ACT);
    const float* cw = P.conv_w + (size_t)layer * 3 * UPW; const float* cb = P.conv_b + (size_t)layer * UPW;
    constexpr int NCH = DFF / 8, TB = 8, NTB = MROWS / TB;
    for (int it = blockIdx.x * NTHREADS + tid; it < NCH * NTB; it += gridDim.x * NTHREADS) {
        const int ch = it % NCH, tb = it / NCH; const int c = ch * 8; const int ua = 256 * (c >> 7) + (c & 127);
        const int row0 = tb * TB; const bool first = (row0 % SEQ) == 0;
        u32x4 pa[TB + 2], pg[TB + 2];
#pragma unroll
        for (int t = 0; t < TB + 2; ++t) { const int r = row0 - 2 + t; const size_t off = (size_t)(r < 0 ? 0 : r) * UPW + ua; pa[t] = *(const u32x4*)(U + off); pg[t] = *(const u32x4*)(U + off + 128); }
        f32x4 wa4[3][2], wg4[3][2], ba4[2], bg4[2];
#pragma unroll
        for (int j = 0; j < 3; ++j)
#pragma unroll
            for (int h = 0; h < 2; ++h) { wa4[j][h] = *(const f32x4*)(cw + (size_t)j * UPW + c + 4 * h); wg4[j][h] = *(const f32x4*)(cw + (size_t)j * UPW + DFF + c + 4 * h); }
#pragma unroll
        for (int h = 0; h < 2; ++h) { ba4[h] = *(const f32x4*)(cb + c + 4 * h); bg4[h] = *(const f32x4*)(cb + DFF + c + 4 * h); }
        __builtin_amdgcn_sched_barrier(0);
        if (first) { pa[0] = (u32x4){0, 0, 0, 0}; pa[1] = pa[0]; pg[0] = pa[0]; pg[1] = pa[0]; }
#pragma unroll
        for (int t = 0; t < TB; ++t) {
            float r[8];
#pragma unroll
            for (int e = 0; e < 8; ++e) { const int w_ = e >> 1; const int h = e >> 2, x = e & 3;
                const float a0 = (e & 1) ? bfhi(pa[t + 2][w_]) : bflo(pa[t + 2][w_]), a1 = (e & 1) ? bfhi(pa[t + 1][w_]) : bflo(pa[t + 1][w_]), a2 = (e & 1) ? bfhi(pa[t][w_]) : bflo(pa[t][w_]);
                const float g0 = (e & 1) ? bfhi(pg[t + 2][w_]) : bflo(pg[t + 2][w_]), g1 = (e & 1) ? bfhi(pg[t + 1][w_]) : bflo(pg[t + 1][w_]), g2 = (e & 1) ? bfhi(pg[t][w_]) : bflo(pg[t][w_]);
                const float ya = ba4[h][x] + wa4[0][h][x] * a0 + wa4[1][h][x] * a1 + wa4[2][h][x] * a2;
                const float yg = bg4[h][x] + wg4[0][h][x] * g0 + wg4[1][h][x] * g1 + wg4[2][h][x] * g2;
                r[e] = ya * yg / (1.f + __expf(-yg)); }
            u32x4 w; w.x = cvtpk(r[0], r[1]); w.y = cvtpk(r[2], r[3]); w.z = cvtpk(r[4], r[5]); w.w = cvtpk(r[6], r[7]);
            *(u32x4*)(ACT + (size_t)(row0 + t) * DFF + c) = w;
        }
    }
}

#define XB_TMO      128
#define XB_XCNT(j)  (256  + 64 * (j))
#define XB_XSUB(j)  (1280 + 64 * (j))
#define XB_XGEN(j)  (2304 + 64 * (j))
#define XB_TOP      3328
#define XB_TOPGEN   3392
#define XCD_BAR_WORDS 3456
#define XB_SPIN_CAP (1u << 27)

__device__ __forceinline__ unsigned xb_ld(unsigned* p)              { return __hip_atomic_load(p, __ATOMIC_RELAXED, __HIP_MEMORY_SCOPE_AGENT); }
__device__ __forceinline__ unsigned xb_add(unsigned* p, unsigned v) { return __hip_atomic_fetch_add(p, v, __ATOMIC_RELAXED, __HIP_MEMORY_SCOPE_AGENT); }
__device__ __forceinline__ unsigned xb_xcc_id() { return (unsigned)__builtin_amdgcn_s_getreg((3 << 11) | 20) & 0xFu; }
#define XB_SPIN(cond, bar) do { unsigned _sp = 0; while (cond) { __builtin_amdgcn_s_sleep(1); \
    if ((++_sp & 255u) == 0u) { if (xb_ld(&(bar)[XB_TMO])) break; if (_sp > XB_SPIN_CAP) { atomicAdd(&(bar)[XB_TMO], 1u); break; } } } } while (0)

struct XcdBarrier {
    unsigned* bar; unsigned x;
    volatile LAS unsigned* st;
};

__device__ __forceinline__ XcdBarrier xcd_barrier_post(unsigned* bar, volatile LAS unsigned* st) {
    XcdBarrier b; b.bar = bar; b.x = xb_xcc_id(); b.st = st;
    if (threadIdx.x == 0) (void)xb_add(&bar[XB_XCNT(b.x)], 1u);
    return b;
}
__device__ __forceinline__ void xcd_barrier_complete(unsigned* bar, unsigned x, unsigned& nloc, unsigned& nx) {
    const unsigned G = gridDim.x * gridDim.y * gridDim.z;
    unsigned sum, cnt, mine, sp = 0u;
    for (;;) {
        sum = 0u; cnt = 0u; mine = 0u;
#pragma unroll
        for (unsigned j = 0; j < 16; ++j) { const unsigned c = xb_ld(&bar[XB_XCNT(j)]); sum += c; cnt += (c > 0u) ? 1u : 0u; mine = (j == x) ? c : mine; }
        if (sum == G) break;
        __builtin_amdgcn_s_sleep(1);
        if ((++sp & 255u) == 0u) { if (xb_ld(&bar[XB_TMO])) break; if (sp > XB_SPIN_CAP) { atomicAdd(&bar[XB_TMO], 1u); break; } }
    }
    nloc = mine > 0u ? mine : 1u; nx = cnt > 0u ? cnt : 1u;
}

__device__ __forceinline__ void xcd_barrier(const XcdBarrier& b) {
    asm volatile("s_waitcnt vmcnt(0)" ::: "memory");
    __syncthreads();
    if (threadIdx.x == 0) {
        unsigned* bar = b.bar;
        __builtin_amdgcn_s_waitcnt(0);
        unsigned nloc = b.st[0], nx = b.st[1];
        if (nloc == 0u) { xcd_barrier_complete(bar, b.x, nloc, nx); b.st[0] = nloc; b.st[1] = nx; }
        const unsigned old = xb_add(&bar[XB_XSUB(b.x)], 1u);
        const unsigned gen = old / nloc;
        if (old + 1u == (gen + 1u) * nloc) {
            __builtin_amdgcn_fence(__ATOMIC_RELEASE, "agent");
            asm volatile("s_waitcnt vmcnt(0)" ::: "memory");
            const unsigned og = xb_add(&bar[XB_TOP], 1u);
            const unsigned tg = og / nx;
            if (og + 1u == (tg + 1u) * nx) xb_add(&bar[XB_TOPGEN], 1u);
            else XB_SPIN(xb_ld(&bar[XB_TOPGEN]) == tg, bar);
            __builtin_amdgcn_fence(__ATOMIC_ACQUIRE, "agent");
            xb_add(&bar[XB_XGEN(b.x)], 1u);
            asm volatile("s_waitcnt vmcnt(0)" ::: "memory");
        } else {
            XB_SPIN(xb_ld(&bar[XB_XGEN(b.x)]) == gen, bar);
            __builtin_amdgcn_fence(__ATOMIC_ACQUIRE, "agent");
            asm volatile("s_waitcnt vmcnt(0)" ::: "memory");
        }
    }
    __syncthreads();
}

__global__ void __launch_bounds__(NTHREADS) fwd_megakernel(Params P) {
    extern __shared__ __attribute__((aligned(16))) unsigned char lds_raw[];
    LAS unsigned char* lds = (LAS unsigned char*)lds_raw;
    int wave0 = __builtin_amdgcn_readfirstlane((int)threadIdx.x >> 6);
    unsigned char* ws0 = P.ws;
    volatile LAS unsigned* bst = (volatile LAS unsigned*)(lds + LDS_BYTES - 64);
    if (threadIdx.x < 2) bst[threadIdx.x] = 0u;
    __syncthreads();
    (void)xcd_barrier_post((unsigned*)(P.ws + WS_CTL) + 4096, bst);
#define GRID_BAR() do { XcdBarrier b_; b_.bar = (unsigned*)(ws0 + WS_CTL) + 4096; b_.x = xb_xcc_id(); b_.st = (volatile LAS unsigned*)(lds + LDS_BYTES - 64); xcd_barrier(b_); } while (0)
    { const int wave = wave0, lane = lane_id_opaque(), tid = wave * 64 + lane;

#ifndef SKIP_P0
    p0_prologue(P, lds, tid, lane, wave);
#endif
    }
    GRID_BAR();

#pragma unroll 1
    for (int layer = 0; layer < DEPTH; ++layer) {
        asm volatile("" : "+s"(wave0), "+s"(ws0));
        const int wave = wave0, lane = lane_id_opaque(), tid = wave * 64 + lane;
        const int G = gridDim.x, gw = blockIdx.x * NWAVES + wave, NGW = G * NWAVES;
        unsigned char* ws = ws0;
        unsigned* ctl = (unsigned*)(ws + WS_CTL);
        const float* xbase = layer == 0 ? P.x : (const float*)(ws + WS_X);
#ifdef PROBE_ZERO_O
        for (size_t i = (size_t)blockIdx.x * NTHREADS + tid; i < (size_t)MROWS * 2048 / 8; i += (size_t)G * NTHREADS) ((u32x4*)(ws + WS_O))[i] = (u32x4){0u, 0u, 0u, 0u};
#endif
        { pg8::Gemm gm{(const pg8::bf16_t*)(ws + WS_XB), (const pg8::bf16_t*)(ws + WS_WIN + layer * SZ_WIN), MROWS, INP, DM};
          pg8::StaticOrder S; S.init(MROWS, INP, G, (int)blockIdx.x);
          pg8::EpiScaleBf16 E{(pg8::bf16_t*)(ws + WS_PROJ), INP, (const float*)(ws + WS_SSP)};
          pg8::gemm_phase<pg8::EpiScaleBf16, pg8::StaticOrder, true, true>(lds, gm, S, E, wave); }
        GRID_BAR();
#ifndef SKIP_CMP
        for (int it = gw; it < 384 + 512; it += NGW) { if (it < 384) item_compress(P, layer, it, lane); else item_kmean(P, it - 384, lane); }
#endif
#ifndef SKIP_MIXA
#ifdef DUP_P2A
        for (int rep_ = 0; rep_ < 2; ++rep_)
        for (;;) { const int u = next_unit(ctl + 64 * (layer * 2 + 0 + 8 * rep_), lds, tid); if (u >= 1536) break; const int ln_ = lane_id_opaque(); unit_mixA(P, lds, u, wave * 64 + ln_, ln_, wave); }
#else
        for (;;) { const int u = next_unit(ctl + 64 * (layer * 2 + 0), lds, tid); if (u >= 1536) break; const int ln_ = lane_id_opaque(); unit_mixA(P, lds, u, wave * 64 + ln_, ln_, wave); }
#endif
#endif
        GRID_BAR();
        for (int r = gw; r < MROWS; r += NGW) item_combineA(P, r, lane);
#ifdef DUP_P2B
        for (int rep_ = 0; rep_ < 2; ++rep_)
        for (;;) { const int u = next_unit(ctl + 64 * (layer * 2 + 1 + 8 * rep_), lds, tid); if (u >= 384 + 1024) break;
#else
        for (;;) { const int u = next_unit(ctl + 64 * (layer * 2 + 1), lds, tid); if (u >= 384 + 1024) break;
#endif
            if (u < 384) {
#ifndef SKIP_NSA
                { const int ln_ = lane_id_opaque(); unit_nsa(P, lds, (u % 6) / 3, (u % 6) % 3, 63 - u / 6, wave * 64 + ln_, ln_, wave); }
#endif
            } else { const int v = u - 384;
#ifndef SKIP_MOBA
                { const int ln_ = lane_id_opaque(); unit_moba(P, lds, (v % 16) / 8, (v % 16) % 8, 63 - v / 16, wave * 64 + ln_, ln_, wave); }
#endif
            } }
        GRID_BAR();
        { pg8::Gemm gm{(const pg8::bf16_t*)(ws + WS_O), (const pg8::bf16_t*)(ws + WS_WOUT + layer * SZ_WOUT), MROWS, DM, DM};
          pg8::StaticOrder S; S.init(MROWS, DM, G, (int)blockIdx.x);
          pg8::EpiResid E{xbase, (float*)(ws + WS_X), (pg8::bf16_t*)(ws + WS_XB), (float*)(ws + WS_SSP)};
          pg8::gemm_phase<pg8::EpiResid, pg8::StaticOrder, true, true>(lds, gm, S, E, wave); }
        GRID_BAR();
        { pg8::Gemm gm{(const pg8::bf16_t*)(ws + WS_XB), (const pg8::bf16_t*)(ws + WS_WUP + layer * SZ_WUP), MROWS, UPW, DM};
          pg8::StaticOrder S; S.init(MROWS, UPW, G, (int)blockIdx.x);
          pg8::EpiScaleBf16 E{(pg8::bf16_t*)(ws + WS_U), UPW, (const float*)(ws + WS_SSP)};
#ifdef DUP_G3
          pg8::gemm_phase<pg8::EpiScaleBf16, pg8::StaticOrder, true, true>(lds, gm, S, E, wave);
#endif
          pg8::gemm_phase<pg8::EpiScaleBf16, pg8::StaticOrder, true, true>(lds, gm, S, E, wave); }
        GRID_BAR();
#ifndef SKIP_CONV
        phase_conv(P, layer, tid);
#ifdef DUP_CONV
        phase_conv(P, layer, tid);
#endif
#endif
        GRID_BAR();
        { pg8::Gemm gm{(const pg8::bf16_t*)(ws + WS_ACT), (const pg8::bf16_t*)(ws + WS_WDN + layer * SZ_WDN), MROWS, DM, DFF};
          pg8::StaticOrder S; S.init(MROWS, DM, G, (int)blockIdx.x);
          pg8::EpiResid E{(const float*)(ws + WS_X), (float*)(ws + WS_X), (pg8::bf16_t*)(ws + WS_XB), (float*)(ws + WS_SSP)};
          pg8::gemm_phase<pg8::EpiResid, pg8::StaticOrder, true, true>(lds, gm, S, E, wave); }
        GRID_BAR();
    }
    const int wave = wave0, lane = lane_id_opaque();
    const int G = gridDim.x, gw = blockIdx.x * NWAVES + wave, NGW = G * NWAVES;
    unsigned char* ws = ws0; (void)G;
    for (int mrow = gw; mrow < MROWS; mrow += NGW) {
        const f32x4* xr = (const f32x4*)((const float*)(ws + WS_X) + (size_t)mrow * DM) + lane; const f32x4* gr = (const f32x4*)P.norm_final + lane;
        f32x4 v[8]; float s = 0.f;
#pragma unroll
        for (int j = 0; j < 8; ++j) { v[j] = xr[64 * j]; s += (v[j][0] * v[j][0] + v[j][1] * v[j][1]) + (v[j][2] * v[j][2] + v[j][3] * v[j][3]); }
#pragma unroll
        for (int o = 1; o < 64; o <<= 1) s += __shfl_xor(s, o);
        const float rs = 1.0f / sqrtf(s * (1.0f / DM) + 1e-6f);
        f32x4* orow = (f32x4*)(P.out + (size_t)mrow * DM) + lane;
#pragma unroll
        for (int j = 0; j < 8; ++j) orow[64 * j] = v[j] * rs * gr[64 * j];
    }
}

extern "C" void kernel_launch(void* const* d_in, const int* in_sizes, int n_in, void* d_out, int out_size, void* d_ws, size_t ws_size, hipStream_t stream) {
    static int grid = 0;
    if (grid == 0) {
        if (n_in != 14 || ws_size < WS_END) { fprintf(stderr, "kernel_launch: unexpected n_in %d or workspace %zu < %zu\n", n_in, ws_size, (size_t)WS_END); grid = -1; return; }
        int dev = 0, cus = 0, per_cu = 0;
        hipGetDevice(&dev); hipDeviceGetAttribute(&cus, hipDeviceAttributeMultiprocessorCount, dev);
        if (hipFuncSetAttribute((const void*)fwd_megakernel, hipFuncAttributeMaxDynamicSharedMemorySize, LDS_BYTES) != hipSuccess) { fprintf(stderr, "kernel_launch: hipFuncSetAttribute failed\n"); grid = -1; return; }
        if (hipOccupancyMaxActiveBlocksPerMultiprocessor(&per_cu, (const void*)fwd_megakernel, NTHREADS, LDS_BYTES) != hipSuccess || per_cu < 1) { fprintf(stderr, "kernel_launch: occupancy query says %d\n", per_cu); per_cu = 1; }
        (void)hipGetLastError();
        grid = cus * 1;
    }
    if (grid < 0) return;
    hipMemsetAsync((char*)d_ws + WS_CTL, 0, CTL_BYTES, stream);
    Params p{};
    p.x = (const float*)d_in[0]; p.rel = (const float*)d_in[1]; p.w_in = (const float*)d_in[2]; p.w_out = (const float*)d_in[3]; p.cmp_w1 = (const float*)d_in[4]; p.cmp_w2 = (const float*)d_in[5];
    p.cmp_pe = (const float*)d_in[6]; p.norm_attn = (const float*)d_in[7]; p.norm_mlp = (const float*)d_in[8]; p.w_up = (const float*)d_in[9]; p.conv_w = (const float*)d_in[10]; p.conv_b = (const float*)d_in[11];
    p.w_down = (const float*)d_in[12]; p.norm_final = (const float*)d_in[13]; p.out = (float*)d_out; p.ws = (unsigned char*)d_ws;
    void* args[] = {&p};
    hipError_t e = hipLaunchCooperativeKernel((const void*)fwd_megakernel, dim3(grid), dim3(NTHREADS), args, LDS_BYTES, stream);
    if (e != hipSuccess) fprintf(stderr, "kernel_launch: cooperative launch failed: %s (grid %d)\n", hipGetErrorString(e), grid);
}
```

Measured before the change: 12.09 ms.

## Fuse causal conv gate into up-projection epilogue and tune attention inner loops

The up-projection GEMM epilogue now applies the RMS scale, the width-3 causal depthwise conv and the SiLU gate directly, writing the activation. Only tile-boundary rows are saved to a small buffer and fixed in a light follow-up pass. This removes the full bf16 round trip of the up-projection output. The diff also folds the bias into the exp for uniform-bias attention tiles, adds a cheaper path for mid-range dilation-1 tiles, and widens the compress GEMM k-loop. It vectorises the MoBA key-mean reduction and adds scaffolding to spread weight conversion across layers, though the default still converts all weights up front. The fused epilogue adds many shuffles and register pressure and relies on subtle boundary handling.

```diff
diff --git a/kernel.hip b/kernel.hip
--- a/kernel.hip
+++ b/kernel.hip
@@ -1,3 +1,5 @@
+#define NO_TAILFILL
+#define FUSE_CONV
 #include <hip/hip_runtime.h>
 #include <hip/hip_cooperative_groups.h>
 #include <cstdio>
@@ -97,6 +99,67 @@
                 ss += __shfl_xor(ss, 16); ss += __shfl_xor(ss, 32);
                 if (fq == 0) ssp[(size_t)row * 32 + u.pn * 4 + wc] = ss; }
             asm volatile("" ::: "memory");
+        }
+    }
+};
+
+struct EpiConvGate {
+    static constexpr bool PERM = true, AFTER_DRAIN = false;
+    bf16_t* ACT; bf16_t* UB; const float* ssp; const float* cw; const float* cb; int dff;
+    __device__ __forceinline__ void operator()(const f32x4 (&acc)[2][2][4][2], const Unit& u, int wr, int wc, int fr, int fq) const {
+        typedef unsigned u32x2v __attribute__((ext_vector_type(2)));
+        const int lane = fq * 16 + fr;
+        const int rbase = u.pm * BM + wr * 64;
+        const int upw = 2 * dff;
+        float rsv[2];
+        { f32x4 t[2][8];
+#pragma unroll
+          for (int j = 0; j < 2; ++j) { const int q = 2 * lane + j; const int row = rbase + (q >> 6) * HALF + (q & 63);
+              const f32x4* p = (const f32x4*)(ssp + (size_t)row * 32);
+#pragma unroll
+              for (int i = 0; i < 8; ++i) t[j][i] = p[i]; }
+          __builtin_amdgcn_sched_barrier(0);
+#pragma unroll
+          for (int j = 0; j < 2; ++j) { float sm = 0.f;
+#pragma unroll
+              for (int i = 0; i < 8; ++i) sm += (t[j][i][0] + t[j][i][1]) + (t[j][i][2] + t[j][i][3]);
+              rsv[j] = 1.0f / sqrtf(sm * (1.0f / 2048.0f) + 1e-6f); } }
+        const int src1 = fq * 16 + ((fr + 15) & 15), src2 = fq * 16 + ((fr + 14) & 15);
+        const int chb = u.pn * HALF + wc * 32 + 8 * fq;
+        const int ucb = u.pn * BM + wc * 32 + 8 * fq;
+#pragma unroll
+        for (int ai = 0; ai < 2; ++ai) {
+#pragma unroll
+            for (int n = 0; n < 2; ++n) {
+                const int ch = chb + 4 * n;
+                const f32x4 wa0 = *(const f32x4*)(cw + ch), wa1 = *(const f32x4*)(cw + upw + ch), wa2 = *(const f32x4*)(cw + 2 * upw + ch);
+                const f32x4 wg0 = *(const f32x4*)(cw + dff + ch), wg1 = *(const f32x4*)(cw + upw + dff + ch), wg2 = *(const f32x4*)(cw + 2 * upw + dff + ch);
+                const f32x4 ba = *(const f32x4*)(cb + ch), bg = *(const f32x4*)(cb + dff + ch);
+                f32x4 pa = {0.f, 0.f, 0.f, 0.f}, pg = {0.f, 0.f, 0.f, 0.f};
+#pragma unroll
+                for (int m = 0; m < 4; ++m) {
+                    const int q = ai * 64 + m * 16 + fr; const float rv0 = __shfl(rsv[0], q >> 1), rv1 = __shfl(rsv[1], q >> 1); const float rsm = (q & 1) ? rv1 : rv0;
+                    const f32x4 va = acc[ai][0][m][n] * rsm, vg = acc[ai][1][m][n] * rsm;
+                    f32x4 a1, a2, g1, g2;
+#pragma unroll
+                    for (int x = 0; x < 4; ++x) {
+                        const float c1 = __shfl(va[x], src1), c2 = __shfl(va[x], src2), e1 = __shfl(vg[x], src1), e2 = __shfl(vg[x], src2);
+                        float d1 = 0.f, d2 = 0.f, f1 = 0.f, f2 = 0.f;
+                        if (m > 0) { d1 = __shfl(pa[x], src1); d2 = __shfl(pa[x], src2); f1 = __shfl(pg[x], src1); f2 = __shfl(pg[x], src2); }
+                        a1[x] = fr >= 1 ? c1 : d1; a2[x] = fr >= 2 ? c2 : d2; g1[x] = fr >= 1 ? e1 : f1; g2[x] = fr >= 2 ? e2 : f2; }
+                    const f32x4 ya = ba + wa0 * va + wa1 * a1 + wa2 * a2, yg = bg + wg0 * vg + wg1 * g1 + wg2 * g2;
+                    float r4[4];
+#pragma unroll
+                    for (int x = 0; x < 4; ++x) r4[x] = ya[x] * yg[x] / (1.f + __expf(-yg[x]));
+                    const int row = rbase + ai * HALF + m * 16 + fr;
+                    if (m > 0 || fr >= 2) { u32x2v w; w.x = cvt_pk_bf16(r4[0], r4[1]); w.y = cvt_pk_bf16(r4[2], r4[3]); *(u32x2v*)(ACT + (size_t)row * dff + ch) = w; }
+                    if ((m == 0 && fr < 2) || (m == 3 && fr >= 14)) { const int k = (m == 0) ? fr : fr - 12; bf16_t* ub = UB + ((size_t)(row >> 6) * 4 + k) * upw + ucb + 4 * n;
+                        u32x2v w; w.x = cvt_pk_bf16(va[0], va[1]); w.y = cvt_pk_bf16(va[2], va[3]); *(u32x2v*)ub = w;
+                        w.x = cvt_pk_bf16(vg[0], vg[1]); w.y = cvt_pk_bf16(vg[2], vg[3]); *(u32x2v*)(ub + HALF) = w; }
+                    pa = va; pg = vg;
+                }
+                asm volatile("" ::: "memory");
+            }
         }
     }
 };
@@ -262,7 +325,8 @@
 constexpr size_t WS_KC = WS_LSE + (size_t)MROWS * 12 * 4;
 constexpr size_t WS_VC = WS_KC + (size_t)BATCH * 3 * 512 * 64 * 2;
 constexpr size_t WS_KMEAN = WS_VC + (size_t)BATCH * 3 * 512 * 64 * 2;
-constexpr size_t WS_END = WS_KMEAN + (size_t)BATCH * 8 * 32 * 64 * 4;
+constexpr size_t WS_UB = WS_KMEAN + (size_t)BATCH * 8 * 32 * 64 * 4;
+constexpr size_t WS_END = WS_UB + (size_t)(MROWS / 64) * 4 * UPW * 2;
 
 constexpr int KP = 160;
 constexpr int TILE_B = 64 * KP;
@@ -326,21 +390,29 @@
     lds_wait();
 }
 
+constexpr int I_IN = 32 * (INP / 32), I_OUT = 32 * 64, I_UP = 32 * (UPW / 32), I_DN = (DFF / 64) * 64, I_W1 = 2 * 32 * 4, I_W2 = 2 * 2 * 2;
+constexpr int I_LAYER = I_IN + I_OUT + I_UP + I_DN + I_W1 + I_W2;
+__device__ __forceinline__ void p0_layer_item(const Params& P, LAS float* scr, int l, int r, int lane) {
+    unsigned char* ws = P.ws;
+    if (r < I_IN) { p0_item<0>(P.w_in + (size_t)l * DM * INW, DM, INW, (bf16_t*)(ws + WS_WIN + l * SZ_WIN), P.norm_attn + l * DM, scr, r / (INP / 32), r % (INP / 32), lane); return; } r -= I_IN;
+    if (r < I_OUT) { p0_item<1>(P.w_out + (size_t)l * DM * DM, DM, DM, (bf16_t*)(ws + WS_WOUT + l * SZ_WOUT), nullptr, scr, r / 64, r % 64, lane); return; } r -= I_OUT;
+    if (r < I_UP) { p0_item<2>(P.w_up + (size_t)l * DM * UPW, DM, UPW, (bf16_t*)(ws + WS_WUP + l * SZ_WUP), P.norm_mlp + l * DM, scr, r / (UPW / 32), r % (UPW / 32), lane); return; } r -= I_UP;
+    if (r < I_DN) { p0_item<1>(P.w_down + (size_t)l * DFF * DM, DFF, DM, (bf16_t*)(ws + WS_WDN + l * SZ_WDN), nullptr, scr, r / 64, r % 64, lane); return; } r -= I_DN;
+    if (r < I_W1) { const int i = r / 128, rr = r % 128; p0_item<1>(P.cmp_w1 + (size_t)(l * 2 + i) * 2048 * 128, 2048, 128, (bf16_t*)(ws + WS_W1T) + (size_t)(l * 2 + i) * 128 * 2048, nullptr, scr, rr / 4, rr % 4, lane); return; } r -= I_W1;
+    { const int i = r / 4, rr = r % 4; p0_item<1>(P.cmp_w2 + (size_t)(l * 2 + i) * 128 * 64, 128, 64, (bf16_t*)(ws + WS_W2T) + (size_t)(l * 2 + i) * 64 * 128, nullptr, scr, rr / 2, rr % 2, lane); }
+}
+#ifdef NO_TAILFILL
+constexpr int P0_LAYERS = DEPTH;
+#else
+constexpr int P0_LAYERS = 1;
+#endif
+constexpr int CONV_UNIT_ITEMS = 64, N_CONV_UNITS = (I_LAYER + CONV_UNIT_ITEMS - 1) / CONV_UNIT_ITEMS;
+
 __device__ __forceinline__ void p0_prologue(const Params& P, LAS unsigned char* lds, int tid, int lane, int wave) {
     unsigned char* ws = P.ws;
     LAS float* scr = (LAS float*)(lds + wave * 16384);
     const int G = gridDim.x, gw = blockIdx.x * NWAVES + wave, NGW = G * NWAVES;
-    constexpr int I_IN = 32 * (INP / 32), I_OUT = 32 * 64, I_UP = 32 * (UPW / 32), I_DN = (DFF / 64) * 64, I_W1 = 2 * 32 * 4, I_W2 = 2 * 2 * 2;
-    constexpr int I_LAYER = I_IN + I_OUT + I_UP + I_DN + I_W1 + I_W2;
-    for (int it = gw; it < DEPTH * I_LAYER; it += NGW) {
-        const int l = it / I_LAYER; int r = it % I_LAYER;
-        if (r < I_IN) { p0_item<0>(P.w_in + (size_t)l * DM * INW, DM, INW, (bf16_t*)(ws + WS_WIN + l * SZ_WIN), P.norm_attn + l * DM, scr, r / (INP / 32), r % (INP / 32), lane); continue; } r -= I_IN;
-        if (r < I_OUT) { p0_item<1>(P.w_out + (size_t)l * DM * DM, DM, DM, (bf16_t*)(ws + WS_WOUT + l * SZ_WOUT), nullptr, scr, r / 64, r % 64, lane); continue; } r -= I_OUT;
-        if (r < I_UP) { p0_item<2>(P.w_up + (size_t)l * DM * UPW, DM, UPW, (bf16_t*)(ws + WS_WUP + l * SZ_WUP), P.norm_mlp + l * DM, scr, r / (UPW / 32), r % (UPW / 32), lane); continue; } r -= I_UP;
-        if (r < I_DN) { p0_item<1>(P.w_down + (size_t)l * DFF * DM, DFF, DM, (bf16_t*)(ws + WS_WDN + l * SZ_WDN), nullptr, scr, r / 64, r % 64, lane); continue; } r -= I_DN;
-        if (r < I_W1) { const int i = r / 128, rr = r % 128; p0_item<1>(P.cmp_w1 + (size_t)(l * 2 + i) * 2048 * 128, 2048, 128, (bf16_t*)(ws + WS_W1T) + (size_t)(l * 2 + i) * 128 * 2048, nullptr, scr, rr / 4, rr % 4, lane); continue; } r -= I_W1;
-        { const int i = r / 4, rr = r % 4; p0_item<1>(P.cmp_w2 + (size_t)(l * 2 + i) * 128 * 64, 128, 64, (bf16_t*)(ws + WS_W2T) + (size_t)(l * 2 + i) * 64 * 128, nullptr, scr, rr / 2, rr % 2, lane); }
-    }
+    for (int it = gw; it < P0_LAYERS * I_LAYER; it += NGW) p0_layer_item(P, scr, it / I_LAYER, it % I_LAYER, lane);
     for (int m = gw; m < MROWS; m += NGW) {
         const f32x4* xr = (const f32x4*)(P.x + (size_t)m * DM) + lane; float s = 0.f;
         u32x2* ob = (u32x2*)((bf16_t*)(ws + WS_XB) + (size_t)m * DM) + lane;
@@ -383,6 +455,7 @@
         bool uni = (k0 >= 0) && (dl_ >= 0) && (maxrel == 0x7fffffff || dh_ <= maxrel);
         if (MODE & 1) uni = uni && (dl_ * dil >= 1513);
         const unsigned uni_di = (unsigned)(dl_ * dil) < (unsigned)(LUTN - 1) ? (unsigned)(dl_ * dil) : (unsigned)(LUTN - 1);
+        const bool mid = (MODE & 1) && !uni && (dil == 1) && (k0 >= 0) && (dl_ >= 0) && (maxrel == 0x7fffffff || dh_ <= maxrel) && (dh_ <= LUTN - 1);
 #pragma unroll
         for (int qg = 0; qg < QG; ++qg) {
             bf16x8 kf[4][2];
@@ -406,15 +479,29 @@
                         vfr[dt][s2] = (bf16x8){lo[0], lo[1], lo[2], lo[3], hi[0], hi[1], hi[2], hi[3]}; }
             }
             __builtin_amdgcn_sched_barrier(0);
-            float mx = -INFINITY;
+            float mx = -INFINITY; float lanebias = 0.f;
             if (uni) {
                 float lb = 0.f;
                 if (MODE & 1) lb = lut[qg * LUTN + uni_di];
-                const float lanebias = allowed ? lb : -INFINITY;
+                lanebias = allowed ? lb : -INFINITY;
+                float mr = -INFINITY;
 #pragma unroll
                 for (int kt = 0; kt < 4; ++kt)
 #pragma unroll
-                    for (int r = 0; r < 4; ++r) { const float sc = __builtin_fmaf(s[kt][r], LOG2E, lanebias); s[kt][r] = sc; mx = fmaxf(mx, sc); }
+                    for (int r = 0; r < 4; ++r) mr = fmaxf(mr, s[kt][r]);
+                mx = allowed ? __builtin_fmaf(mr, LOG2E, lb) : -INFINITY;
+            } else if (mid) {
+                const LAS float* lp = lut + qg * LUTN + (qc - k0 - 4 * g - 63);
+                float bv[4][4];
+#pragma unroll
+                for (int kt = 0; kt < 4; ++kt)
+#pragma unroll
+                    for (int r = 0; r < 4; ++r) bv[kt][r] = lp[63 - 16 * kt - r];
+                __builtin_amdgcn_sched_barrier(0);
+#pragma unroll
+                for (int kt = 0; kt < 4; ++kt)
+#pragma unroll
+                    for (int r = 0; r < 4; ++r) { float sc = __builtin_fmaf(s[kt][r], LOG2E, bv[kt][r]); sc = allowed ? sc : -INFINITY; s[kt][r] = sc; mx = fmaxf(mx, sc); }
             } else {
                 float bv[4][4];
 #pragma unroll
@@ -434,10 +521,17 @@
             mx = fmaxf(mx, __shfl_xor(mx, 16)); mx = fmaxf(mx, __shfl_xor(mx, 32));
             const float mnew = fmaxf(m[qg], mx); const float alpha = fexp2(m[qg] - mnew); m[qg] = mnew;
             float rs = 0.f;
-#pragma unroll
-            for (int kt = 0; kt < 4; ++kt)
-#pragma unroll
-                for (int r = 0; r < 4; ++r) { const float p = fexp2(s[kt][r] - mnew); s[kt][r] = p; rs += p; }
+            if (uni) { const float cb_ = lanebias - mnew;
+#pragma unroll
+                for (int kt = 0; kt < 4; ++kt)
+#pragma unroll
+                    for (int r = 0; r < 4; ++r) { const float p = fexp2(__builtin_fmaf(s[kt][r], LOG2E, cb_)); s[kt][r] = p; rs += p; }
+            } else {
+#pragma unroll
+                for (int kt = 0; kt < 4; ++kt)
+#pragma unroll
+                    for (int r = 0; r < 4; ++r) { const float p = fexp2(s[kt][r] - mnew); s[kt][r] = p; rs += p; }
+            }
             rs += __shfl_xor(rs, 16); rs += __shfl_xor(rs, 32);
             l[qg] = l[qg] * alpha + rs;
             if (MODE & 4) {
@@ -622,6 +716,9 @@
 }
 
 __device__ __forceinline__ float sigmoidf_(float x) { return 1.f / (1.f + __expf(-x)); }
+#ifndef NSA_QG
+#define NSA_QG 2
+#endif
 __device__ __forceinline__ void unit_nsa(const Params& P, LAS unsigned char* lds, int b, int kv, int c, int tid, int lane, int wave) {
     unsigned char* ws = P.ws; const bf16_t* proj = (const bf16_t*)(ws + WS_PROJ);
     const int g = lane >> 4, i16 = lane & 15;
@@ -641,36 +738,36 @@
     const int qcc = (tok - 31) >> 4;
     const int qcw0 = (t0 + 16 * wave - 31) >> 4, qcw1 = (t0 + 16 * wave + 15 - 31) >> 4;
 #pragma unroll 1
-    for (int hp = 0; hp < 2; ++hp) {
-        bf16x8 qf[2][2];
-#pragma unroll
-        for (int q = 0; q < 2; ++q)
-#pragma unroll
-            for (int ks = 0; ks < 2; ++ks) qf[q][ks] = *(const bf16x8*)(proj + row * INP + CQ_OFF + (kv * 4 + hp * 2 + q) * 64 + ks * 32 + g * 8);
-        f32x4 o[2][4]; float m[2], l[2]; flash_init<2>(o, m, l);
-        float il[2] = {0.f, 0.f};
+    for (int hp = 0; hp < 4 / NSA_QG; ++hp) {
+        bf16x8 qf[NSA_QG][2];
+#pragma unroll
+        for (int q = 0; q < NSA_QG; ++q)
+#pragma unroll
+            for (int ks = 0; ks < 2; ++ks) qf[q][ks] = *(const bf16x8*)(proj + row * INP + CQ_OFF + (kv * 4 + hp * NSA_QG + q) * 64 + ks * 32 + g * 8);
+        f32x4 o[NSA_QG][4]; float m[NSA_QG], l[NSA_QG]; flash_init<NSA_QG>(o, m, l);
+        float il[NSA_QG]; for (int q_ = 0; q_ < NSA_QG; ++q_) il[q_] = 0.f;
 #ifdef NSA_CMP_FAKEKV
         Src S{proj + (size_t)b * SEQ * INP + CKV_OFF + 4 * 192 + kv * 64, proj + (size_t)b * SEQ * INP + CKV_OFF + 5 * 192 + kv * 64, INP, 1, 0};
 #else
         Src S{(const bf16_t*)(ws + WS_KC) + (size_t)(b * 3 + kv) * 512 * 64, (const bf16_t*)(ws + WS_VC) + (size_t)(b * 3 + kv) * 512 * 64, 64, 1, 0};
 #endif
 #ifdef NSA_CMP_SINGLE
-        flash_run<2, 0>(lds, S, ntc, qf, o, m, l, qcc, qcw0, qcw1, 0x7fffffff, nullptr, nullptr, il, nullptr, false, 0, lane, tid);
-#pragma unroll
-        for (int q = 0; q < 2; ++q) il[q] = l[q] > 0.f ? 1.f / l[q] : 0.f;
+        flash_run<NSA_QG, 0>(lds, S, ntc, qf, o, m, l, qcc, qcw0, qcw1, 0x7fffffff, nullptr, nullptr, il, nullptr, false, 0, lane, tid);
+#pragma unroll
+        for (int q = 0; q < NSA_QG; ++q) il[q] = l[q] > 0.f ? 1.f / l[q] : 0.f;
         (void)impw;
 #elif !defined(NSA_NO_CMP)
-        flash_run<2, 2>(lds, S, ntc, qf, o, m, l, qcc, qcw0, qcw1, 0x7fffffff, nullptr, nullptr, il, nullptr, false, 0, lane, tid);
-#pragma unroll
-        for (int q = 0; q < 2; ++q) { il[q] = l[q] > 0.f ? 1.f / l[q] : 0.f; l[q] = 0.f; }
-        flash_run<2, 4>(lds, S, ntc, qf, o, m, l, qcc, qcw0, qcw1, 0x7fffffff, nullptr, nullptr, il, impw, hp != 0, 0, lane, tid);
+        flash_run<NSA_QG, 2>(lds, S, ntc, qf, o, m, l, qcc, qcw0, qcw1, 0x7fffffff, nullptr, nullptr, il, nullptr, false, 0, lane, tid);
+#pragma unroll
+        for (int q = 0; q < NSA_QG; ++q) { il[q] = l[q] > 0.f ? 1.f / l[q] : 0.f; l[q] = 0.f; }
+        flash_run<NSA_QG, 4>(lds, S, ntc, qf, o, m, l, qcc, qcw0, qcw1, 0x7fffffff, nullptr, nullptr, il, impw, hp != 0, 0, lane, tid);
 #else
         (void)S; (void)impw;
 #endif
 #pragma unroll
-        for (int q = 0; q < 2; ++q) { const float gt = sigmoidf_(bf2f(gatep[(hp * 2 + q) * 3 + 0])); const float sc = il[q] * gt;
-#pragma unroll
-            for (int dt = 0; dt < 4; ++dt) *(f32x4*)(tot + (hp * 2 + q) * 64 + 16 * dt + 4 * g) = o[q][dt] * sc; }
+        for (int q = 0; q < NSA_QG; ++q) { const float gt = sigmoidf_(bf2f(gatep[(hp * NSA_QG + q) * 3 + 0])); const float sc = il[q] * gt;
+#pragma unroll
+            for (int dt = 0; dt < 4; ++dt) *(f32x4*)(tot + (hp * NSA_QG + q) * 64 + 16 * dt + 4 * g) = o[q][dt] * sc; }
     }
 #ifndef NSA_NO_TOPK
     lds_wait();
@@ -712,40 +809,40 @@
 #endif
     const int kfirst = t0 - 512 > 0 ? t0 - 512 : 0; const int ntw = (t0 + 128 - kfirst) / 64;
 #pragma unroll 1
-    for (int hp = 0; hp < 2; ++hp) {
-        bf16x8 qf[2][2];
-#pragma unroll
-        for (int q = 0; q < 2; ++q)
-#pragma unroll
-            for (int ks = 0; ks < 2; ++ks) qf[q][ks] = *(const bf16x8*)(proj + row * INP + CQ_OFF + (kv * 4 + hp * 2 + q) * 64 + ks * 32 + g * 8);
-        f32x4 o[2][4]; float m[2], l[2];
-        const float il[2] = {0.f, 0.f};
+    for (int hp = 0; hp < 4 / NSA_QG; ++hp) {
+        bf16x8 qf[NSA_QG][2];
+#pragma unroll
+        for (int q = 0; q < NSA_QG; ++q)
+#pragma unroll
+            for (int ks = 0; ks < 2; ++ks) qf[q][ks] = *(const bf16x8*)(proj + row * INP + CQ_OFF + (kv * 4 + hp * NSA_QG + q) * 64 + ks * 32 + g * 8);
+        f32x4 o[NSA_QG][4]; float m[NSA_QG], l[NSA_QG];
+        float il[NSA_QG]; for (int q_ = 0; q_ < NSA_QG; ++q_) il[q_] = 0.f;
         __syncthreads();
         if (tid == 0) { int n = 0; for (int j = 0; j <= ownmax; ++j) if ((misc[4 + (j >> 5)] >> (j & 31)) & 1u) { tl[2 * n] = 64 * j; tl[2 * n + 1] = j; ++n; } }
 #ifndef NSA_NO_SLC
-        { flash_init<2>(o, m, l);
+        { flash_init<NSA_QG>(o, m, l);
           Src S{proj + (size_t)b * SEQ * INP + CKV_OFF + 2 * 192 + kv * 64, proj + (size_t)b * SEQ * INP + CKV_OFF + 3 * 192 + kv * 64, INP, 1, 0};
-          flash_run<2, 1>(lds, S, nts, qf, o, m, l, tok, t0 + 16 * wave, t0 + 16 * wave + 15, 0x7fffffff, selp, wunS, il, nullptr, false, hp * 2, lane, tid);
-#pragma unroll
-          for (int q = 0; q < 2; ++q) { const float gt = sigmoidf_(bf2f(gatep[(hp * 2 + q) * 3 + 1])); const float sc = (l[q] > 0.f ? 1.f / l[q] : 0.f) * gt;
-#pragma unroll
-              for (int dt = 0; dt < 4; ++dt) { float* tp = tot + (hp * 2 + q) * 64 + 16 * dt + 4 * g; *(f32x4*)tp = *(const f32x4*)tp + o[q][dt] * sc; } }
+          flash_run<NSA_QG, 1>(lds, S, nts, qf, o, m, l, tok, t0 + 16 * wave, t0 + 16 * wave + 15, 0x7fffffff, selp, wunS, il, nullptr, false, hp * NSA_QG, lane, tid);
+#pragma unroll
+          for (int q = 0; q < NSA_QG; ++q) { const float gt = sigmoidf_(bf2f(gatep[(hp * NSA_QG + q) * 3 + 1])); const float sc = (l[q] > 0.f ? 1.f / l[q] : 0.f) * gt;
+#pragma unroll
+              for (int dt = 0; dt < 4; ++dt) { float* tp = tot + (hp * NSA_QG + q) * 64 + 16 * dt + 4 * g; *(f32x4*)tp = *(const f32x4*)tp + o[q][dt] * sc; } }
         }
 #endif
         if (tid < ntw) { tl[2 * tid] = kfirst + 64 * tid; tl[2 * tid + 1] = -1; }
-        { flash_init<2>(o, m, l);
+        { flash_init<NSA_QG>(o, m, l);
           Src S{proj + (size_t)b * SEQ * INP + CKV_OFF + 4 * 192 + kv * 64, proj + (size_t)b * SEQ * INP + CKV_OFF + 5 * 192 + kv * 64, INP, 1, 0};
 #ifndef NSA_NO_WIN
-          flash_run<2, 1>(lds, S, ntw, qf, o, m, l, tok, t0 + 16 * wave, t0 + 16 * wave + 15, 511, nullptr, nullptr, il, nullptr, false, hp * 2, lane, tid);
+          flash_run<NSA_QG, 1>(lds, S, ntw, qf, o, m, l, tok, t0 + 16 * wave, t0 + 16 * wave + 15, 511, nullptr, nullptr, il, nullptr, false, hp * NSA_QG, lane, tid);
 #else
           (void)S;
 #endif
           bf16_t* O = (bf16_t*)(ws + WS_O) + row * 2048 + 1280 + (kv * 4) * 64;
 #pragma unroll
-          for (int q = 0; q < 2; ++q) { const float gt = sigmoidf_(bf2f(gatep[(hp * 2 + q) * 3 + 2])); const float sc = (l[q] > 0.f ? 1.f / l[q] : 0.f) * gt;
-#pragma unroll
-              for (int dt = 0; dt < 4; ++dt) { const f32x4 v = *(const f32x4*)(tot + (hp * 2 + q) * 64 + 16 * dt + 4 * g) + o[q][dt] * sc;
-                  u32x2 w; w.x = cvtpk(v[0], v[1]); w.y = cvtpk(v[2], v[3]); *(u32x2*)(O + (hp * 2 + q) * 64 + 16 * dt + 4 * g) = w; } }
+          for (int q = 0; q < NSA_QG; ++q) { const float gt = sigmoidf_(bf2f(gatep[(hp * NSA_QG + q) * 3 + 2])); const float sc = (l[q] > 0.f ? 1.f / l[q] : 0.f) * gt;
+#pragma unroll
+              for (int dt = 0; dt < 4; ++dt) { const f32x4 v = *(const f32x4*)(tot + (hp * NSA_QG + q) * 64 + 16 * dt + 4 * g) + o[q][dt] * sc;
+                  u32x2 w; w.x = cvtpk(v[0], v[1]); w.y = cvtpk(v[2], v[3]); *(u32x2*)(O + (hp * NSA_QG + q) * 64 + 16 * dt + 4 * g) = w; } }
         }
     }
 }
@@ -765,15 +862,15 @@
     for (int h = 0; h < 8; ++h) acc[h] = (f32x4){0.f, 0.f, 0.f, 0.f};
     const bf16_t* w1l = w1t + (size_t)i16 * 2048 + 8 * g;
 #pragma unroll 1
-    for (int ks = 0; ks < 64; ks += 2) {
-        bf16x8 bq[2], af[2][8];
-#pragma unroll
-        for (int u = 0; u < 2; ++u) { bq[u] = *(const bf16x8*)(src + (size_t)(ks >> 1) * INP + u * 32);
+    for (int ks = 0; ks < 64; ks += 4) {
+        bf16x8 bq[4], af[4][8];
+#pragma unroll
+        for (int u = 0; u < 4; ++u) { bq[u] = *(const bf16x8*)(src + (size_t)((ks + u) >> 1) * INP + (u & 1) * 32);
 #pragma unroll
             for (int h = 0; h < 8; ++h) af[u][h] = *(const bf16x8*)(w1l + (size_t)(16 * h) * 2048 + 32 * (ks + u)); }
         __builtin_amdgcn_sched_barrier(0);
 #pragma unroll
-        for (int u = 0; u < 2; ++u)
+        for (int u = 0; u < 4; ++u)
 #pragma unroll
             for (int h = 0; h < 8; ++h) acc[h] = mfma16(af[u][h], bq[u], acc[h]);
     }
@@ -798,11 +895,23 @@
 __device__ __forceinline__ void item_kmean(const Params& P, int it, int lane) {
     unsigned char* ws = P.ws; const bf16_t* proj = (const bf16_t*)(ws + WS_PROJ);
     const int blk = it & 31, h = (it >> 5) & 7, b = it >> 8;
-    const bf16_t* src = proj + ((size_t)b * SEQ + blk * 256) * INP + B_OFF + 512 + h * 64 + lane;
-    float s = 0.f;
-#pragma unroll 8
-    for (int r = 0; r < 256; ++r) s += bf2f(src[(size_t)r * INP]);
-    ((float*)(ws + WS_KMEAN))[(size_t)it * 64 + lane] = s * (1.f / 256.f);
+    const int rg = lane >> 3, dch = lane & 7;
+    const bf16_t* src = proj + ((size_t)b * SEQ + blk * 256 + rg) * INP + B_OFF + 512 + h * 64 + dch * 8;
+    u32x4 v[32];
+#pragma unroll
+    for (int i = 0; i < 32; ++i) v[i] = *(const u32x4*)(src + (size_t)(8 * i) * INP);
+    __builtin_amdgcn_sched_barrier(0);
+    float sm[8];
+#pragma unroll
+    for (int e = 0; e < 8; ++e) sm[e] = 0.f;
+#pragma unroll
+    for (int i = 0; i < 32; ++i)
+#pragma unroll
+        for (int w = 0; w < 4; ++w) { sm[2 * w] += bflo(v[i][w]); sm[2 * w + 1] += bfhi(v[i][w]); }
+#pragma unroll
+    for (int e = 0; e < 8; ++e) { sm[e] += __shfl_xor(sm[e], 8); sm[e] += __shfl_xor(sm[e], 16); sm[e] += __shfl_xor(sm[e], 32); }
+    if (rg == 0) { float* dst = (float*)(ws + WS_KMEAN) + (size_t)it * 64 + dch * 8;
+        *(f32x4*)dst = (f32x4){sm[0], sm[1], sm[2], sm[3]} * (1.f / 256.f); *(f32x4*)(dst + 4) = (f32x4){sm[4], sm[5], sm[6], sm[7]} * (1.f / 256.f); }
 }
 __device__ __forceinline__ void item_combineA(const Params& P, int row, int lane) {
     unsigned char* ws = P.ws; const float* lse = (const float*)(ws + WS_LSE) + (size_t)row * 12; bf16_t* O = (bf16_t*)(ws + WS_O) + (size_t)row * 2048;
@@ -845,6 +954,34 @@
             u32x4 w; w.x = cvtpk(r[0], r[1]); w.y = cvtpk(r[2], r[3]); w.z = cvtpk(r[4], r[5]); w.w = cvtpk(r[6], r[7]);
             *(u32x4*)(ACT + (size_t)(row0 + t) * DFF + c) = w;
         }
+    }
+}
+
+__device__ __forceinline__ void phase_convfix(const Params& P, int layer, int tid) {
+    unsigned char* ws = P.ws; const bf16_t* UB = (const bf16_t*)(ws + WS_UB); bf16_t* ACT = (bf16_t*)(ws + WS_ACT);
+    const float* cw = P.conv_w + (size_t)layer * 3 * UPW; const float* cb = P.conv_b + (size_t)layer * UPW;
+    constexpr int NCH = DFF / 8, NS = MROWS / 64;
+    for (int it = blockIdx.x * NTHREADS + tid; it < NCH * 2 * NS; it += gridDim.x * NTHREADS) {
+        const int ch = it % NCH, lr = (it / NCH) & 1, sl = it / (2 * NCH); const int c = ch * 8; const int ua = 256 * (c >> 7) + (c & 127);
+        const bool first = (sl % (SEQ / 64)) == 0;
+        const int slp = sl > 0 ? sl - 1 : 0;
+        const bf16_t* r0 = UB + ((size_t)sl * 4 + lr) * UPW + ua;
+        const bf16_t* r1 = lr == 0 ? UB + ((size_t)slp * 4 + 3) * UPW + ua : UB + ((size_t)sl * 4 + 0) * UPW + ua;
+        const bf16_t* r2 = lr == 0 ? UB + ((size_t)slp * 4 + 2) * UPW + ua : UB + ((size_t)slp * 4 + 3) * UPW + ua;
+        u32x4 a0 = *(const u32x4*)r0, g0 = *(const u32x4*)(r0 + 128), a1 = *(const u32x4*)r1, g1 = *(const u32x4*)(r1 + 128), a2 = *(const u32x4*)r2, g2 = *(const u32x4*)(r2 + 128);
+        const u32x4 z = {0, 0, 0, 0};
+        if (first && lr == 0) { a1 = z; g1 = z; }
+        if (first) { a2 = z; g2 = z; }
+        float r[8];
+#pragma unroll
+        for (int e = 0; e < 8; ++e) { const int w_ = e >> 1;
+            const float x0 = (e & 1) ? bfhi(a0[w_]) : bflo(a0[w_]), x1 = (e & 1) ? bfhi(a1[w_]) : bflo(a1[w_]), x2 = (e & 1) ? bfhi(a2[w_]) : bflo(a2[w_]);
+            const float y0 = (e & 1) ? bfhi(g0[w_]) : bflo(g0[w_]), y1 = (e & 1) ? bfhi(g1[w_]) : bflo(g1[w_]), y2 = (e & 1) ? bfhi(g2[w_]) : bflo(g2[w_]);
+            const float ya = cb[c + e] + cw[c + e] * x0 + cw[UPW + c + e] * x1 + cw[2 * UPW + c + e] * x2;
+            const float yg = cb[DFF + c + e] + cw[DFF + c + e] * y0 + cw[UPW + DFF + c + e] * y1 + cw[2 * UPW + DFF + c + e] * y2;
+            r[e] = ya * yg / (1.f + __expf(-yg)); }
+        u32x4 w; w.x = cvtpk(r[0], r[1]); w.y = cvtpk(r[2], r[3]); w.z = cvtpk(r[4], r[5]); w.w = cvtpk(r[6], r[7]);
+        *(u32x4*)(ACT + (size_t)(sl * 64 + lr) * DFF + c) = w;
     }
 }
 
@@ -930,6 +1067,9 @@
 
 #ifndef SKIP_P0
     p0_prologue(P, lds, tid, lane, wave);
+#ifdef DUP_P0
+    p0_prologue(P, lds, tid, lane, wave);
+#endif
 #endif
     }
     GRID_BAR();
@@ -952,6 +1092,9 @@
         GRID_BAR();
 #ifndef SKIP_CMP
         for (int it = gw; it < 384 + 512; it += NGW) { if (it < 384) item_compress(P, layer, it, lane); else item_kmean(P, it - 384, lane); }
+#ifdef DUP_CMP
+        for (int it = gw; it < 384 + 512; it += NGW) { if (it < 384) item_compress(P, layer, it, lane); else item_kmean(P, it - 384, lane); }
+#endif
 #endif
 #ifndef SKIP_MIXA
 #ifdef DUP_P2A
@@ -967,7 +1110,12 @@
         for (int rep_ = 0; rep_ < 2; ++rep_)
         for (;;) { const int u = next_unit(ctl + 64 * (layer * 2 + 1 + 8 * rep_), lds, tid); if (u >= 384 + 1024) break;
 #else
-        for (;;) { const int u = next_unit(ctl + 64 * (layer * 2 + 1), lds, tid); if (u >= 384 + 1024) break;
+        const int n_units_b = 384 + 1024 + ((P0_LAYERS == 1 && layer + 1 < DEPTH) ? N_CONV_UNITS : 0);
+        for (;;) { const int u = next_unit(ctl + 64 * (layer * 2 + 1), lds, tid); if (u >= n_units_b) break;
+            if (u >= 384 + 1024) {
+                LAS float* scr = (LAS float*)(lds + wave * 16384); const int ln_ = lane_id_opaque();
+                for (int k = 0; k < CONV_UNIT_ITEMS / NWAVES; ++k) { const int r = (u - 384 - 1024) * CONV_UNIT_ITEMS + wave * (CONV_UNIT_ITEMS / NWAVES) + k; if (r < I_LAYER) p0_layer_item(P, scr, layer + 1, r, ln_); }
+                continue; }
 #endif
             if (u < 384) {
 #ifndef SKIP_NSA
@@ -984,6 +1132,15 @@
           pg8::EpiResid E{xbase, (float*)(ws + WS_X), (pg8::bf16_t*)(ws + WS_XB), (float*)(ws + WS_SSP)};
           pg8::gemm_phase<pg8::EpiResid, pg8::StaticOrder, true, true>(lds, gm, S, E, wave); }
         GRID_BAR();
+#ifdef FUSE_CONV
+        { pg8::Gemm gm{(const pg8::bf16_t*)(ws + WS_XB), (const pg8::bf16_t*)(ws + WS_WUP + layer * SZ_WUP), MROWS, UPW, DM};
+          pg8::StaticOrder S; S.init(MROWS, UPW, G, (int)blockIdx.x);
+          pg8::EpiConvGate E{(pg8::bf16_t*)(ws + WS_ACT), (pg8::bf16_t*)(ws + WS_UB), (const float*)(ws + WS_SSP), P.conv_w + (size_t)layer * 3 * UPW, P.conv_b + (size_t)layer * UPW, DFF};
+          pg8::gemm_phase<pg8::EpiConvGate, pg8::StaticOrder, true, true>(lds, gm, S, E, wave); }
+        GRID_BAR();
+        phase_convfix(P, layer, tid);
+        GRID_BAR();
+#else
         { pg8::Gemm gm{(const pg8::bf16_t*)(ws + WS_XB), (const pg8::bf16_t*)(ws + WS_WUP + layer * SZ_WUP), MROWS, UPW, DM};
           pg8::StaticOrder S; S.init(MROWS, UPW, G, (int)blockIdx.x);
           pg8::EpiScaleBf16 E{(pg8::bf16_t*)(ws + WS_U), UPW, (const float*)(ws + WS_SSP)};
@@ -999,6 +1156,7 @@
 #endif
 #endif
         GRID_BAR();
+#endif
         { pg8::Gemm gm{(const pg8::bf16_t*)(ws + WS_ACT), (const pg8::bf16_t*)(ws + WS_WDN + layer * SZ_WDN), MROWS, DM, DFF};
           pg8::StaticOrder S; S.init(MROWS, DM, G, (int)blockIdx.x);
           pg8::EpiResid E{(const float*)(ws + WS_X), (float*)(ws + WS_X), (pg8::bf16_t*)(ws + WS_XB), (float*)(ws + WS_SSP)};
```

Measured after the change: 11.63 ms. 1.04x faster.
